# Kernel optimization log

Hardware: AMD Instinct MI355X
Metric: run time of the kernel (lower is better)

## Reference

```python
"""One inference step of a hybrid streaming encoder trunk (DEPTH layers, Hymba-style parallel head groups).

Each layer:
  h = RMSNorm(x); p = h @ w_in (ONE combined projection, columns split among head groups)
  group A (8 q heads / 2 kv heads, head_dim 64): sliding-window GQA with per-head QK RMS-norm, rotary (theta 1e4),
          learned per-head attention sinks; chunk-causal window = own 64-frame chunk + the 2 previous whole chunks
          (WINDOW=128 rounded up to whole chunks), evaluated in banded chunk blocks.
  group B (8 heads x 64): RWKV-7 time mixing (token shift on the projected group columns, data-dependent decay,
          in-context learning rate a, vector-valued generalised delta-rule state update, per-head GroupNorm, r*k bonus,
          low-rank sigmoid gate), per-token recurrence via lax.scan.
  x = x + concat(A, B) @ w_out   (ONE output projection)
  x = x + relu(RMSNorm(x) @ w_up)^2 @ w_down

Inputs:
  x_prompt (BATCH, SEQ, D_MODEL), positions 0..SEQ-1, no history
  x_sample (DEC_BATCH, DEC_SEQ, D_MODEL), positions PAST_LEN..PAST_LEN+DEC_SEQ-1
  cache_attn_k, cache_attn_v (DEPTH, DEC_BATCH, min(WINDOW, PAST_LEN), ATT_KV_HEADS, HEAD_DIM): newest K (post norm+rope) / V rows
  state_rwkv_wkv (DEPTH, DEC_BATCH, RWKV_HEADS, RWKV_N, RWKV_N): RWKV-7 state S[value, key]
  state_rwkv_shift (DEPTH, DEC_BATCH, RWKV_COLS): last projected RWKV-group row (token-shift buffer)
  followed by weights stacked with a leading DEPTH axis.

Returns (y_prompt, y_sample,
  prompt_k (DEPTH, BATCH, min(WINDOW, SEQ), ATT_KV_HEADS, HEAD_DIM), prompt_v (same),
  prompt_wkv (DEPTH, BATCH, RWKV_HEADS, RWKV_N, RWKV_N), prompt_shift (DEPTH, BATCH, RWKV_COLS),
  sample_k (DEPTH, DEC_BATCH, DEC_SEQ, ATT_KV_HEADS, HEAD_DIM), sample_v (same),
  sample_wkv (DEPTH, DEC_BATCH, RWKV_HEADS, RWKV_N, RWKV_N), sample_shift (DEPTH, DEC_BATCH, RWKV_COLS)).
"""
import jax, jax.numpy as jnp
from jax import lax

D_MODEL = 1024
BATCH = 32
SEQ = 2048
DEPTH = 1
DEC_BATCH = 32
DEC_SEQ = 16
PAST_LEN = 4096

CHUNK = 64
WINDOW = 128
WIN_CHUNKS = WINDOW // CHUNK
HEAD_DIM = 64
ATT_HEADS = 8
ATT_KV_HEADS = 2
ATT_GROUP = ATT_HEADS // ATT_KV_HEADS
ATT_SCALE = HEAD_DIM ** -0.5
ROPE_THETA = 10000.0
RWKV_HEADS = 8
RWKV_N = 64
RWKV_W = RWKV_HEADS * RWKV_N
DECAY_LORA = 64
AAA_LORA = 64
GATE_LORA = 160
D_FF = 4 * D_MODEL
ATT_Q = ATT_HEADS * HEAD_DIM
ATT_KV = ATT_KV_HEADS * HEAD_DIM
ATT_COLS = ATT_Q + 2 * ATT_KV
RWKV_COLS = 3 * RWKV_W + DECAY_LORA + AAA_LORA + GATE_LORA
IN_COLS = ATT_COLS + RWKV_COLS
MIX_W = ATT_Q + RWKV_W
RWKV_SPLITS = (RWKV_W, 2 * RWKV_W, 3 * RWKV_W, 3 * RWKV_W + DECAY_LORA, 3 * RWKV_W + DECAY_LORA + AAA_LORA)
NORM_EPS = 1e-6
GN_EPS = 64e-5


def _rms(x, g, eps=NORM_EPS):
    xf = x.astype(jnp.float32)
    y = xf * lax.rsqrt(jnp.mean(xf * xf, axis=-1, keepdims=True) + eps)
    return (y * g.astype(jnp.float32)).astype(x.dtype)


def _rope(x, pos):
    half = HEAD_DIM // 2
    inv = ROPE_THETA ** (-jnp.arange(half, dtype=jnp.float32) / half)
    ang = pos.astype(jnp.float32)[:, None] * inv[None, :]
    cos = jnp.cos(ang)[:, None, :]
    sin = jnp.sin(ang)[:, None, :]
    xf = x.astype(jnp.float32)
    x1, x2 = xf[..., :half], xf[..., half:]
    return jnp.concatenate([x1 * cos - x2 * sin, x2 * cos + x1 * sin], axis=-1).astype(x.dtype)


def _sink_probs(s, sink):
    m = jnp.maximum(jnp.max(s, axis=-1), sink)
    p = jnp.exp(s - m[..., None])
    denom = jnp.sum(p, axis=-1) + jnp.exp(sink - m)
    return p / denom[..., None]


def _swa_prompt(q, k, v, sinks):
    B, S = q.shape[:2]
    nc = S // CHUNK
    span = (WIN_CHUNKS + 1) * CHUNK
    qb = q.reshape(B, nc, CHUNK, ATT_KV_HEADS, ATT_GROUP, HEAD_DIM)
    pad = ((0, 0), (WIN_CHUNKS * CHUNK, 0), (0, 0), (0, 0))
    kp = jnp.pad(k, pad).reshape(B, nc + WIN_CHUNKS, CHUNK, ATT_KV_HEADS, HEAD_DIM)
    vp = jnp.pad(v, pad).reshape(B, nc + WIN_CHUNKS, CHUNK, ATT_KV_HEADS, HEAD_DIM)
    kb = jnp.concatenate([kp[:, j:j + nc] for j in range(WIN_CHUNKS + 1)], axis=2)
    vb = jnp.concatenate([vp[:, j:j + nc] for j in range(WIN_CHUNKS + 1)], axis=2)
    s = jnp.einsum('bnqkgd,bnskd->bnkgqs', qb, kb, preferred_element_type=jnp.float32) * ATT_SCALE
    key_chunk = jnp.arange(nc)[:, None] + jnp.arange(span)[None, :] // CHUNK - WIN_CHUNKS
    s = jnp.where((key_chunk >= 0)[None, :, None, None, None, :], s, -jnp.inf)
    sink = sinks.reshape(ATT_KV_HEADS, ATT_GROUP)[:, :, None].astype(jnp.float32)
    pr = _sink_probs(s, sink)
    o = jnp.einsum('bnkgqs,bnskd->bnqkgd', pr.astype(vb.dtype), vb, preferred_element_type=jnp.float32)
    return o.reshape(B, S, ATT_Q).astype(q.dtype)


def _swa_sample(q, k_all, v_all, sinks):
    B, T = q.shape[:2]
    qg = q.reshape(B, T, ATT_KV_HEADS, ATT_GROUP, HEAD_DIM)
    s = jnp.einsum('btkgd,bskd->bkgts', qg, k_all, preferred_element_type=jnp.float32) * ATT_SCALE
    sink = sinks.reshape(ATT_KV_HEADS, ATT_GROUP)[:, :, None].astype(jnp.float32)
    pr = _sink_probs(s, sink)
    o = jnp.einsum('bkgts,bskd->btkgd', pr.astype(v_all.dtype), v_all, preferred_element_type=jnp.float32)
    return o.reshape(B, T, ATT_Q).astype(q.dtype)


def _wkv_scan(r, w, k, v, a, b, s0):
    def step(S, inp):
        r_t, w_t, k_t, v_t, a_t, b_t = inp
        sa = jnp.einsum('bhij,bhj->bhi', S, a_t)
        S = S * w_t[:, :, None, :] + sa[..., None] * b_t[:, :, None, :] + v_t[..., None] * k_t[:, :, None, :]
        y = jnp.einsum('bhij,bhj->bhi', S, r_t)
        return S, y
    xs = tuple(jnp.moveaxis(t, 1, 0) for t in (r, w, k, v, a, b))
    s_last, ys = lax.scan(step, s0.astype(jnp.float32), xs)
    return jnp.moveaxis(ys, 0, 1), s_last


def _rwkv(p_rw, shift_prev, wkv0, shift_mu, decay_w0, decay_w2, iclr_a0, iclr_a2, gate_g2,
          k_k, k_a, r_k, lnx_g, lnx_b):
    B, T = p_rw.shape[:2]
    f32 = jnp.float32
    prev = jnp.concatenate([shift_prev[:, None, :].astype(p_rw.dtype), p_rw[:, :-1]], axis=1)
    xs = p_rw + (prev - p_rw) * shift_mu
    r, k, v, wd, ad, gd = jnp.split(xs, RWKV_SPLITS, axis=-1)
    w = -jax.nn.softplus(-(decay_w0 + jnp.tanh(wd) @ decay_w2)) - 0.5
    a = jax.nn.sigmoid(iclr_a0 + ad @ iclr_a2)
    g = jax.nn.sigmoid(gd) @ gate_g2
    heads = lambda t: t.reshape(B, T, RWKV_HEADS, RWKV_N).astype(f32)
    kk = heads(k * k_k)
    kk = kk / jnp.maximum(jnp.sqrt(jnp.sum(kk * kk, axis=-1, keepdims=True)), 1e-12)
    k = k * (1 + (a - 1) * k_a)
    rh, kh, vh, ah = heads(r), heads(k), heads(v), heads(a)
    decay = jnp.exp(-jnp.exp(heads(w)))
    y, wkv = _wkv_scan(rh, decay, kh, vh, -kk, kk * ah, wkv0)
    mu = jnp.mean(y, axis=-1, keepdims=True)
    var = jnp.mean(jnp.square(y - mu), axis=-1, keepdims=True)
    y = ((y - mu) * lax.rsqrt(var + GN_EPS)).reshape(B, T, RWKV_W) * lnx_g.astype(f32) + lnx_b.astype(f32)
    bonus = jnp.sum(rh * kh * r_k.astype(f32), axis=-1, keepdims=True) * vh
    y = (y + bonus.reshape(B, T, RWKV_W)) * g.astype(f32)
    return y.astype(p_rw.dtype), wkv, p_rw[:, -1]


def _layer(x, pos, k_past, v_past, shift_prev, wkv0, ln1_g, w_in, q_norm_g, k_norm_g, attn_sinks,
           shift_mu, decay_w0, decay_w2, iclr_a0, iclr_a2, gate_g2, k_k, k_a, r_k, lnx_g, lnx_b,
           w_out, ln2_g, w_up, w_down):
    B, T, _ = x.shape
    h = _rms(x, ln1_g)
    p = h @ w_in
    q, k, v, p_rw = jnp.split(p, (ATT_Q, ATT_Q + ATT_KV, ATT_COLS), axis=-1)
    q = _rope(_rms(q.reshape(B, T, ATT_HEADS, HEAD_DIM), q_norm_g), pos)
    k = _rope(_rms(k.reshape(B, T, ATT_KV_HEADS, HEAD_DIM), k_norm_g), pos)
    v = v.reshape(B, T, ATT_KV_HEADS, HEAD_DIM)
    if k_past is None:
        att = _swa_prompt(q, k, v, attn_sinks)
        rows = min(WINDOW, T)
        new_k, new_v = k[:, T - rows:], v[:, T - rows:]
    else:
        k_all = jnp.concatenate([k_past.astype(k.dtype), k], axis=1)
        v_all = jnp.concatenate([v_past.astype(v.dtype), v], axis=1)
        att = _swa_sample(q, k_all, v_all, attn_sinks)
        new_k, new_v = k, v
    rw, wkv, shift_last = _rwkv(p_rw, shift_prev, wkv0, shift_mu, decay_w0, decay_w2, iclr_a0, iclr_a2,
                                gate_g2, k_k, k_a, r_k, lnx_g, lnx_b)
    x = x + jnp.concatenate([att, rw], axis=-1) @ w_out
    u = jax.nn.relu(_rms(x, ln2_g) @ w_up)
    x = x + (u * u) @ w_down
    return x, new_k, new_v, wkv, shift_last


def setup_inputs(seed: int = 0) -> dict:
    key = jax.random.key(seed)
    ks = iter(jax.random.split(key, 32))
    nrm = lambda shape, scale: jax.random.normal(next(ks), shape, jnp.float32) * scale
    L = DEPTH
    kv_rows = min(WINDOW, PAST_LEN)
    return {
        'x_prompt': nrm((BATCH, SEQ, D_MODEL), 1.0),
        'x_sample': nrm((DEC_BATCH, DEC_SEQ, D_MODEL), 1.0),
        'cache_attn_k': nrm((L, DEC_BATCH, kv_rows, ATT_KV_HEADS, HEAD_DIM), 1.0),
        'cache_attn_v': nrm((L, DEC_BATCH, kv_rows, ATT_KV_HEADS, HEAD_DIM), 1.0),
        'state_rwkv_wkv': nrm((L, DEC_BATCH, RWKV_HEADS, RWKV_N, RWKV_N), 0.3),
        'state_rwkv_shift': nrm((L, DEC_BATCH, RWKV_COLS), 1.0),
        'ln1_g': 1.0 + nrm((L, D_MODEL), 0.02),
        'w_in': nrm((L, D_MODEL, IN_COLS), D_MODEL ** -0.5),
        'q_norm_g': 1.0 + nrm((L, HEAD_DIM), 0.02),
        'k_norm_g': 1.0 + nrm((L, HEAD_DIM), 0.02),
        'attn_sinks': nrm((L, ATT_HEADS), 0.5),
        'shift_mu': jax.random.uniform(next(ks), (L, RWKV_COLS), jnp.float32),
        'decay_w0': -1.0 + nrm((L, RWKV_W), 0.5),
        'decay_w2': nrm((L, DECAY_LORA, RWKV_W), 0.5 * DECAY_LORA ** -0.5),
        'iclr_a0': nrm((L, RWKV_W), 0.3),
        'iclr_a2': nrm((L, AAA_LORA, RWKV_W), 0.5 * AAA_LORA ** -0.5),
        'gate_g2': nrm((L, GATE_LORA, RWKV_W), GATE_LORA ** -0.5),
        'k_k': 0.85 + nrm((L, RWKV_W), 0.02),
        'k_a': 1.0 + nrm((L, RWKV_W), 0.02),
        'r_k': nrm((L, RWKV_HEADS, RWKV_N), 0.1),
        'lnx_g': 1.0 + nrm((L, RWKV_W), 0.02),
        'lnx_b': nrm((L, RWKV_W), 0.02),
        'w_out': nrm((L, MIX_W, D_MODEL), MIX_W ** -0.5),
        'ln2_g': 1.0 + nrm((L, D_MODEL), 0.02),
        'w_up': nrm((L, D_MODEL, D_FF), D_MODEL ** -0.5),
        'w_down': nrm((L, D_FF, D_MODEL), D_FF ** -0.5),
    }


def reference(x_prompt, x_sample, cache_attn_k, cache_attn_v, state_rwkv_wkv, state_rwkv_shift,
              ln1_g, w_in, q_norm_g, k_norm_g, attn_sinks, shift_mu, decay_w0, decay_w2, iclr_a0, iclr_a2,
              gate_g2, k_k, k_a, r_k, lnx_g, lnx_b, w_out, ln2_g, w_up, w_down):
    Bp, Tp = x_prompt.shape[:2]
    Bs, Ts = x_sample.shape[:2]
    pos_p = jnp.arange(Tp)
    pos_s = PAST_LEN + jnp.arange(Ts)
    hp, hs = x_prompt, x_sample
    p_k, p_v, p_wkv, p_shift = [], [], [], []
    s_k, s_v, s_wkv, s_shift = [], [], [], []
    for l in range(DEPTH):
        lw = (ln1_g[l], w_in[l], q_norm_g[l], k_norm_g[l], attn_sinks[l], shift_mu[l], decay_w0[l],
              decay_w2[l], iclr_a0[l], iclr_a2[l], gate_g2[l], k_k[l], k_a[l], r_k[l], lnx_g[l], lnx_b[l],
              w_out[l], ln2_g[l], w_up[l], w_down[l])
        zero_shift = jnp.zeros((Bp, RWKV_COLS), hp.dtype)
        zero_wkv = jnp.zeros((Bp, RWKV_HEADS, RWKV_N, RWKV_N), jnp.float32)
        hp, a1, a2, a3, a4 = _layer(hp, pos_p, None, None, zero_shift, zero_wkv, *lw)
        hs, b1, b2, b3, b4 = _layer(hs, pos_s, cache_attn_k[l], cache_attn_v[l], state_rwkv_shift[l],
                                    state_rwkv_wkv[l], *lw)
        p_k.append(a1); p_v.append(a2); p_wkv.append(a3); p_shift.append(a4)
        s_k.append(b1); s_v.append(b2); s_wkv.append(b3); s_shift.append(b4)
    return (hp, hs, jnp.stack(p_k), jnp.stack(p_v), jnp.stack(p_wkv), jnp.stack(p_shift),
            jnp.stack(s_k), jnp.stack(s_v), jnp.stack(s_wkv), jnp.stack(s_shift))
```

## Files before the change

### kernel.hip

```cpp
#include <hip/hip_runtime.h>
#include <hip/hip_cooperative_groups.h>
#include <cstdio>
#include <cstdint>
namespace cg = cooperative_groups;

#ifndef MK_N_LAUNCHES
#define MK_N_LAUNCHES 1
#endif

#define GAS __attribute__((address_space(1)))
#define LAS __attribute__((address_space(3)))
typedef unsigned short bf16_t;
typedef short bf16x8 __attribute__((ext_vector_type(8)));
typedef short s16x4 __attribute__((ext_vector_type(4)));
typedef float f32x2 __attribute__((ext_vector_type(2)));
typedef float f32x4 __attribute__((ext_vector_type(4)));
typedef float f32x16 __attribute__((ext_vector_type(16)));
typedef unsigned u32x2 __attribute__((ext_vector_type(2)));
typedef unsigned u32x4 __attribute__((ext_vector_type(4)));
typedef __bf16 bf16v2 __attribute__((ext_vector_type(2)));
#define DI __device__ __forceinline__

constexpr int D_MODEL = 1024, SEQ = 2048, BATCH = 32, DEC_SEQ = 16;
constexpr int MP = BATCH * SEQ;
constexpr int MS = BATCH * DEC_SEQ;
constexpr int MT = MP + MS;
constexpr int IN_COLS = 2592, IN_PAD = 2816;
constexpr int RW_COLS = 1824, D_FF = 4096;
constexpr int NPOS = SEQ + DEC_SEQ;

constexpr size_t O_PK = 67633152, O_PV = 68157440, O_PW = 68681728, O_PS = 69730304, O_SK = 69788672, O_SV = 69854208, O_SW = 69919744, O_SS = 70968320;

constexpr size_t al256(size_t x) { return (x + 255) & ~(size_t)255; }
constexpr size_t WS_WIN = 0;
constexpr size_t WS_WOUT = WS_WIN + (size_t)IN_PAD * 1024 * 2;
constexpr size_t WS_WUP = WS_WOUT + (size_t)1024 * 1024 * 2;
constexpr size_t WS_WDN = WS_WUP + (size_t)4096 * 1024 * 2;
constexpr size_t WS_W2T = WS_WDN + (size_t)4096 * 1024 * 2;
constexpr size_t WS_A2T = WS_W2T + 512 * 64 * 2;
constexpr size_t WS_G2T = WS_A2T + 512 * 64 * 2;
constexpr size_t WS_ROPE = al256(WS_G2T + 512 * 160 * 2);
constexpr size_t WS_SSQ = al256(WS_ROPE + (size_t)NPOS * 64 * 4);
constexpr size_t WS_X1B = al256(WS_SSQ + (size_t)MT * 16 * 4);
constexpr size_t WS_H = al256(WS_X1B + (size_t)MT * 1024 * 2);
constexpr size_t WS_Q = WS_H + (size_t)MT * 1024 * 2;
constexpr size_t WS_K = WS_Q + (size_t)MT * 512 * 2;
constexpr size_t WS_V = WS_K + (size_t)MT * 128 * 2;
constexpr size_t WS_PRW = WS_V + (size_t)MT * 128 * 2;
constexpr size_t WS_MIX = WS_PRW + (size_t)MT * RW_COLS * 2;
constexpr size_t WS_AEND = WS_MIX + (size_t)MT * 1024 * 2;
constexpr size_t WS_U = WS_H;
static_assert(WS_U + (size_t)MT * 4096 * 2 <= WS_AEND, "U overlay");
constexpr size_t WS_CTL = al256(WS_AEND);
constexpr size_t CTL_BYTES = 16384;
constexpr size_t WS_END = WS_CTL + CTL_BYTES;
static_assert(WS_END <= (size_t)1 << 30, "workspace");

constexpr int LDS_BYTES = 163840;

DI unsigned pk2(float lo, float hi) { f32x2 v = {lo, hi}; return __builtin_bit_cast(unsigned, __builtin_convertvector(v, bf16v2)); }
DI float bf2f(unsigned short b) { return __builtin_bit_cast(float, (unsigned)b << 16); }
DI float bflo(unsigned w) { return __builtin_bit_cast(float, w << 16); }
DI float bfhi(unsigned w) { return __builtin_bit_cast(float, w & 0xffff0000u); }
DI u32x4 pk8(f32x4 a, f32x4 b) { u32x4 w; w.x = pk2(a[0], a[1]); w.y = pk2(a[2], a[3]); w.z = pk2(b[0], b[1]); w.w = pk2(b[2], b[3]); return w; }
DI float wave_sum(float v) {
#pragma unroll
    for (int o = 1; o < 64; o <<= 1) v += __shfl_xor(v, o);
    return v;
}
template <int CTRL> DI float dpp_f(float x) { return __builtin_bit_cast(float, __builtin_amdgcn_mov_dpp(__builtin_bit_cast(int, x), CTRL, 0xf, 0xf, true)); }
DI float quad_sum(float x) { x += dpp_f<0xB1>(x); x += dpp_f<0x4E>(x); return x; }
DI float oct_sum(float x) { x = quad_sum(x); x += dpp_f<0x141>(x); return x; }
#define LDS_WAIT() asm volatile("s_waitcnt lgkmcnt(0)" ::: "memory")

namespace pg8 {
constexpr int BM = 256, BK = 64, HALF = 128, HTB = HALF * BK * 2, STAGE_BYTES = 8 * HTB, NXCD = 8, WGM = 8;
__host__ __device__ __forceinline__ int lds_byte(int r, int c) { const int st = (r >> 4) * 2 + (c >> 5), rr = r & 15, cc = c & 31, ob = rr * 64 + cc * 2; return st * 1024 + (ob ^ (((ob >> 9) & 1) << 5)); }
__host__ __device__ __forceinline__ void stage_rc(int b, int& R, int& C) { const int st = b / 1024, sb = b % 1024, swz = sb ^ (((sb >> 9) & 1) << 5); R = (st >> 1) * 16 + swz / 64; C = (st & 1) * 32 + (swz % 64) / 2; }
struct Unit { int pm, pn; };
struct Gemm { const bf16_t* A; const bf16_t* Bt; int M, N, K; };
struct StaticOrder {
    int nM, nN, nwg, G, c;
    __host__ __device__ void init(int M, int N, int G_, int c_) { nM = M / BM; nN = N / BM; nwg = nM * nN; G = G_; c = c_; }
    __host__ __device__ bool next(int i, Unit& u) const {
        const long L = (long)i * G + c; if (L >= nwg) return false;
        int wgid = (int)L; { const int q = nwg / NXCD, r = nwg % NXCD, xcd = wgid % NXCD, off = wgid / NXCD; wgid = (xcd < r ? xcd * (q + 1) : r * (q + 1) + (xcd - r) * q) + off; }
        const int nig = WGM * nN, gid = wgid / nig, fm = gid * WGM, gsz = (nM - fm) < WGM ? (nM - fm) : WGM;
        u.pm = fm + ((wgid % nig) % gsz); u.pn = (wgid % nig) / gsz; return true;
    }
};
template <class Epi, class Sched, bool ALIGN_EPI = true, bool SP2 = true>
__device__ __forceinline__ void gemm_phase(LAS unsigned char* lds, const Gemm g, const Sched& S, const Epi& E) {
    const int tid = threadIdx.x, wid = __builtin_amdgcn_readfirstlane(tid >> 6), lane = tid & 63, wr = wid >> 2, wc = wid & 3, fr = lane & 15, fq = lane >> 4;
    const int K = g.K, nt = K / BK;
    unsigned voffA[2];
#pragma unroll
    for (int i = 0; i < 2; ++i) { int R, C; stage_rc(tid * 16 + i * 8192, R, C); voffA[i] = (unsigned)(R * K + C) * 2u; }
    const size_t kstep = (size_t)(BK * 2);
    const size_t hstep = (size_t)HALF * K * 2;
    const size_t tstep = 2 * hstep;
    const unsigned ldsw = (unsigned)wid * 1024u;
    const int aoff = lds_byte(wr * 64 + fr, fq * 8), boff = lds_byte(wc * 32 + fr, fq * 8);
#define PG8_SA(b, h) (((b) * 2 + (h)) * HTB)
#define PG8_SB(b, h) ((4 + (b) * 2 + (h)) * HTB)
#define PG8_STAGE(bufoff, gbase, voff) do { _Pragma("unroll") for (int _i = 0; _i < 2; ++_i) \
        __builtin_amdgcn_global_load_lds((const unsigned*)((const char*)(gbase) + (voff)[_i]), (LAS unsigned*)(lds + (bufoff) + ldsw + _i * 8192), 16, 0, 0); } while (0)
#define PG8_LDA(dst, b, h) do { _Pragma("unroll") for (int m = 0; m < 4; ++m) _Pragma("unroll") for (int k = 0; k < 2; ++k) dst[m][k] = *(const LAS bf16x8*)(lds + PG8_SA(b, h) + aoff + m * 2048 + k * 1024); } while (0)
#define PG8_LDB(dst, b, h) do { _Pragma("unroll") for (int n = 0; n < 2; ++n) _Pragma("unroll") for (int k = 0; k < 2; ++k) dst[n][k] = *(const LAS bf16x8*)(lds + PG8_SB(b, h) + boff + n * 2048 + k * 1024); } while (0)
#define PG8_MMA(ai, bj, At, Bt) do { __builtin_amdgcn_s_setprio(1); _Pragma("unroll") for (int m = 0; m < 4; ++m) _Pragma("unroll") for (int n = 0; n < 2; ++n) _Pragma("unroll") for (int k = 0; k < 2; ++k) \
        acc[ai][bj][m][n] = __builtin_amdgcn_mfma_f32_16x16x32_bf16(Bt[n][k], At[m][k], acc[ai][bj][m][n], 0, 0, 0); __builtin_amdgcn_s_setprio(0); } while (0)
#define PG8_WAIT_V(n) asm volatile("s_waitcnt vmcnt(" #n ")" ::: "memory")
#define PG8_WAIT_L(n) asm volatile("s_waitcnt lgkmcnt(" #n ")" ::: "memory")
#define PG8_BAR __builtin_amdgcn_s_barrier()
#define PG8_SCHED __builtin_amdgcn_sched_barrier(0)
    Unit cur, nxt; int ui = 0;
    if (!S.next(0, cur)) return;
    f32x4 acc[2][2][4][2];
#pragma unroll
    for (int a = 0; a < 2; ++a)
#pragma unroll
        for (int b = 0; b < 2; ++b)
#pragma unroll
            for (int m = 0; m < 4; ++m)
#pragma unroll
                for (int n = 0; n < 2; ++n) acc[a][b][m][n] = (f32x4){0.f, 0.f, 0.f, 0.f};
    bf16x8 At[4][2], B0[2][2], B1[2][2];
    const char* cA = (const char*)g.A + (size_t)cur.pm * tstep; const char* cB = (const char*)g.Bt + (size_t)cur.pn * tstep;
    if constexpr (SP2) {
        PG8_STAGE(PG8_SB(0, 0), cB, voffA); PG8_STAGE(PG8_SB(0, 1), cB + hstep, voffA); PG8_STAGE(PG8_SA(0, 0), cA, voffA); PG8_STAGE(PG8_SA(0, 1), cA + hstep, voffA);
        if (wr == 1) PG8_BAR;
        PG8_WAIT_V(2); PG8_BAR;
        PG8_STAGE(PG8_SB(1, 0), cB + kstep, voffA); PG8_STAGE(PG8_SA(1, 0), cA + kstep, voffA); PG8_STAGE(PG8_SB(1, 1), cB + hstep + kstep, voffA);
        PG8_WAIT_V(6); PG8_BAR;
    } else {
        PG8_STAGE(PG8_SB(0, 0), cB, voffA); PG8_STAGE(PG8_SA(0, 0), cA, voffA); PG8_STAGE(PG8_SB(0, 1), cB + hstep, voffA); PG8_STAGE(PG8_SA(0, 1), cA + hstep, voffA);
        if (wr == 1) PG8_BAR;
        PG8_WAIT_V(4); PG8_BAR;
        PG8_STAGE(PG8_SB(1, 0), cB + kstep, voffA); PG8_STAGE(PG8_SA(1, 0), cA + kstep, voffA); PG8_STAGE(PG8_SB(1, 1), cB + hstep + kstep, voffA);
        PG8_WAIT_V(6); PG8_BAR;
    }
    for (;;) {
        const bool has_next = S.next(ui + 1, nxt);
        const char* nA = has_next ? (const char*)g.A + (size_t)nxt.pm * tstep : cA; const char* nB = has_next ? (const char*)g.Bt + (size_t)nxt.pn * tstep : cB;
        for (int t = 0; t < nt; t += 2) {
            const bool last = (t == nt - 2);
            const char* a1 = cA + (size_t)(t + 1) * kstep;
            const char* a2 = last ? nA : cA + (size_t)(t + 2) * kstep; const char* b2 = last ? nB : cB + (size_t)(t + 2) * kstep;
            const char* a3 = a2 + kstep; const char* b3 = b2 + kstep;
            if constexpr (SP2) {
            PG8_LDB(B0, 0, 0); PG8_LDB(B1, 0, 1); PG8_SCHED; PG8_LDA(At, 0, 0); PG8_STAGE(PG8_SA(1, 1), a1 + hstep, voffA);
            PG8_WAIT_V(8); PG8_WAIT_L(0); PG8_BAR; PG8_MMA(0, 0, At, B0); PG8_MMA(0, 1, At, B1); PG8_BAR; PG8_SCHED;
            PG8_LDA(At, 0, 1); PG8_STAGE(PG8_SB(0, 0), b2, voffA); PG8_STAGE(PG8_SB(0, 1), b2 + hstep, voffA); PG8_STAGE(PG8_SA(0, 0), a2, voffA);
            PG8_WAIT_V(8); PG8_WAIT_L(0); PG8_BAR; PG8_MMA(1, 0, At, B0); PG8_MMA(1, 1, At, B1); PG8_BAR; PG8_SCHED;
            PG8_LDB(B0, 1, 0); PG8_LDB(B1, 1, 1); PG8_SCHED; PG8_LDA(At, 1, 0); PG8_STAGE(PG8_SA(0, 1), a2 + hstep, voffA);
            PG8_WAIT_V(8); PG8_WAIT_L(0); PG8_BAR; PG8_MMA(0, 0, At, B0); PG8_MMA(0, 1, At, B1); PG8_BAR; PG8_SCHED;
            PG8_LDA(At, 1, 1); PG8_STAGE(PG8_SB(1, 0), b3, voffA); PG8_STAGE(PG8_SB(1, 1), b3 + hstep, voffA); PG8_STAGE(PG8_SA(1, 0), a3, voffA);
            PG8_WAIT_V(8); PG8_WAIT_L(0); PG8_BAR; PG8_MMA(1, 0, At, B0); PG8_MMA(1, 1, At, B1); PG8_BAR; PG8_SCHED;
            } else {
            PG8_LDB(B0, 0, 0); PG8_SCHED; PG8_LDA(At, 0, 0); PG8_STAGE(PG8_SA(1, 1), a1 + hstep, voffA);
            PG8_WAIT_L(8); PG8_BAR; PG8_WAIT_L(0); PG8_MMA(0, 0, At, B0); PG8_BAR; PG8_SCHED;
            PG8_LDB(B1, 0, 1); PG8_STAGE(PG8_SB(0, 0), b2, voffA);
            PG8_BAR; PG8_WAIT_L(0); PG8_MMA(0, 1, At, B1); PG8_BAR;
            PG8_LDA(At, 0, 1); PG8_STAGE(PG8_SA(0, 0), a2, voffA);
            PG8_BAR; PG8_WAIT_L(0); PG8_MMA(1, 0, At, B0); PG8_BAR; PG8_SCHED;
            PG8_STAGE(PG8_SB(0, 1), b2 + hstep, voffA);
            PG8_WAIT_V(6); PG8_BAR; PG8_MMA(1, 1, At, B1); PG8_BAR;
            PG8_LDB(B0, 1, 0); PG8_SCHED; PG8_LDA(At, 1, 0); PG8_STAGE(PG8_SA(0, 1), a2 + hstep, voffA);
            PG8_WAIT_L(8); PG8_BAR; PG8_WAIT_L(0); PG8_MMA(0, 0, At, B0); PG8_BAR; PG8_SCHED;
            PG8_LDB(B1, 1, 1); PG8_STAGE(PG8_SB(1, 0), b3, voffA);
            PG8_BAR; PG8_WAIT_L(0); PG8_MMA(0, 1, At, B1); PG8_BAR;
            PG8_LDA(At, 1, 1); PG8_STAGE(PG8_SA(1, 0), a3, voffA);
            PG8_BAR; PG8_WAIT_L(0); PG8_MMA(1, 0, At, B0); PG8_BAR; PG8_SCHED;
            PG8_STAGE(PG8_SB(1, 1), b3 + hstep, voffA);
            PG8_WAIT_V(6); PG8_BAR; PG8_MMA(1, 1, At, B1); PG8_BAR;
            }
        }
        if constexpr (ALIGN_EPI) { if (wr == 0) PG8_BAR; }
        E(acc, cur, wr, wc, fr, fq);
        if (!has_next) break;
#pragma unroll
        for (int a = 0; a < 2; ++a)
#pragma unroll
            for (int b = 0; b < 2; ++b)
#pragma unroll
                for (int m = 0; m < 4; ++m)
#pragma unroll
                    for (int n = 0; n < 2; ++n) acc[a][b][m][n] = (f32x4){0.f, 0.f, 0.f, 0.f};
        cur = nxt; cA = nA; cB = nB; ++ui;
        if constexpr (ALIGN_EPI) { if (wr == 1) PG8_BAR; }
    }
    PG8_WAIT_V(0);
    if constexpr (!ALIGN_EPI) { if (wr == 0) PG8_BAR; }
    PG8_BAR;
#undef PG8_SA
#undef PG8_SB
#undef PG8_STAGE
#undef PG8_LDA
#undef PG8_LDB
#undef PG8_MMA
#undef PG8_WAIT_V
#undef PG8_WAIT_L
#undef PG8_BAR
#undef PG8_SCHED
}
}

enum { MAP_NAT = 0, MAP_A = 1, MAP_B = 2 };
DI int rowmap(int mode, int c) {
    if (mode == MAP_NAT) return c;
    if (mode == MAP_A) { const int rem = c & 31; return (c & ~31) + 16 * ((rem >> 2) & 1) + 4 * (rem >> 3) + (rem & 3); }
    const int rem = c & 255; return (c & ~255) + 128 * ((rem >> 5) & 1) + 32 * (rem >> 6) + 16 * ((rem >> 2) & 1) + 4 * ((rem >> 3) & 3) + (rem & 3);
}

struct EpiIn {
    GAS bf16_t* Q; GAS bf16_t* Kb; GAS bf16_t* Vb; GAS bf16_t* PRW; GAS float* out; const GAS float* rope; const GAS float* qg; const GAS float* kg;
    DI void operator()(const f32x4 (&acc)[2][2][4][2], const pg8::Unit& u, int wr, int wc, int fr, int fq) const {
        const int H = u.pn * 4 + wc;
        const int row0 = u.pm * 256 + wr * 64 + fr;
        if (H < 10) {
            const bool isq = H < 8;
            const GAS float* g = isq ? qg : kg;
            f32x4 gv[2][2];
#pragma unroll
            for (int bj = 0; bj < 2; ++bj)
#pragma unroll
                for (int n = 0; n < 2; ++n) gv[bj][n] = *(const GAS f32x4*)(g + 32 * bj + 8 * fq + 4 * n);
#pragma unroll
            for (int ai = 0; ai < 2; ++ai)
#pragma unroll
                for (int m = 0; m < 4; ++m) {
                    const int row = row0 + ai * 128 + m * 16;
                    float ss = 0.f;
#pragma unroll
                    for (int bj = 0; bj < 2; ++bj)
#pragma unroll
                        for (int n = 0; n < 2; ++n) { const f32x4 x = acc[ai][bj][m][n]; ss += (x[0] * x[0] + x[1] * x[1]) + (x[2] * x[2] + x[3] * x[3]); }
                    ss += __shfl_xor(ss, 16); ss += __shfl_xor(ss, 32);
                    float rinv = __builtin_amdgcn_rsqf(ss * (1.f / 64.f) + 1e-6f);
                    if (isq) rinv *= 0.125f;
                    const bool samp = row >= MP;
                    const int rs = row - MP;
                    const int b = samp ? (rs >> 4) : (row >> 11), t = samp ? (rs & 15) : (row & 2047);
                    const int pi = samp ? (SEQ + t) : t;
                    const GAS float* rp = rope + (size_t)pi * 64 + 8 * fq;
                    f32x4 o1[2], o2[2];
#pragma unroll
                    for (int n = 0; n < 2; ++n) {
                        const f32x4 c4 = *(const GAS f32x4*)(rp + 4 * n), s4 = *(const GAS f32x4*)(rp + 32 + 4 * n);
                        const f32x4 x1 = acc[ai][0][m][n] * rinv * gv[0][n], x2 = acc[ai][1][m][n] * rinv * gv[1][n];
                        o1[n] = x1 * c4 - x2 * s4; o2[n] = x2 * c4 + x1 * s4;
                    }
                    if (isq) {
                        GAS bf16_t* qp = Q + (size_t)row * 512 + 64 * H + 8 * fq;
                        *(GAS u32x4*)qp = pk8(o1[0], o1[1]); *(GAS u32x4*)(qp + 32) = pk8(o2[0], o2[1]);
                    } else {
                        const int kvh = H - 8;
                        GAS bf16_t* kp = Kb + (size_t)row * 128 + 64 * kvh + 8 * fq;
                        *(GAS u32x4*)kp = pk8(o1[0], o1[1]); *(GAS u32x4*)(kp + 32) = pk8(o2[0], o2[1]);
                        if (samp || t >= SEQ - 128) {
                            GAS float* op = samp ? out + O_SK + ((size_t)(b * 16 + t) * 2 + kvh) * 64 + 8 * fq : out + O_PK + ((size_t)(b * 128 + (t - (SEQ - 128))) * 2 + kvh) * 64 + 8 * fq;
                            *(GAS f32x4*)op = o1[0]; *(GAS f32x4*)(op + 4) = o1[1]; *(GAS f32x4*)(op + 32) = o2[0]; *(GAS f32x4*)(op + 36) = o2[1];
                        }
                    }
                }
        } else if (H < 12) {
            const int kvh = H - 10;
#pragma unroll
            for (int ai = 0; ai < 2; ++ai)
#pragma unroll
                for (int m = 0; m < 4; ++m) {
                    const int row = row0 + ai * 128 + m * 16;
                    const bool samp = row >= MP;
                    const int rs = row - MP;
                    const int b = samp ? (rs >> 4) : (row >> 11), t = samp ? (rs & 15) : (row & 2047);
                    GAS bf16_t* vp = Vb + (size_t)row * 128 + 64 * kvh + 8 * fq;
                    *(GAS u32x4*)vp = pk8(acc[ai][0][m][0], acc[ai][0][m][1]); *(GAS u32x4*)(vp + 32) = pk8(acc[ai][1][m][0], acc[ai][1][m][1]);
                    if (samp || t >= SEQ - 128) {
                        GAS float* op = samp ? out + O_SV + ((size_t)(b * 16 + t) * 2 + kvh) * 64 + 8 * fq : out + O_PV + ((size_t)(b * 128 + (t - (SEQ - 128))) * 2 + kvh) * 64 + 8 * fq;
                        *(GAS f32x4*)op = acc[ai][0][m][0]; *(GAS f32x4*)(op + 4) = acc[ai][0][m][1]; *(GAS f32x4*)(op + 32) = acc[ai][1][m][0]; *(GAS f32x4*)(op + 36) = acc[ai][1][m][1];
                    }
                }
        } else {
            const int cr0 = (H - 12) * 64 + 8 * fq;
#pragma unroll
            for (int ai = 0; ai < 2; ++ai)
#pragma unroll
                for (int m = 0; m < 4; ++m) {
                    const int row = row0 + ai * 128 + m * 16;
                    const bool samp = row >= MP;
                    const int rs = row - MP;
                    const int b = samp ? (rs >> 4) : (row >> 11), t = samp ? (rs & 15) : (row & 2047);
                    const bool lastrow = samp ? (t == DEC_SEQ - 1) : (t == SEQ - 1);
#pragma unroll
                    for (int bj = 0; bj < 2; ++bj) {
                        const int cr = cr0 + 32 * bj;
                        if (cr < RW_COLS) {
                            *(GAS u32x4*)(PRW + (size_t)row * RW_COLS + cr) = pk8(acc[ai][bj][m][0], acc[ai][bj][m][1]);
                            if (lastrow) { GAS float* op = out + (samp ? O_SS : O_PS) + (size_t)b * RW_COLS + cr; *(GAS f32x4*)op = acc[ai][bj][m][0]; *(GAS f32x4*)(op + 4) = acc[ai][bj][m][1]; }
                        }
                    }
                }
        }
    }
};
struct EpiOut {
    const GAS float* xp; const GAS float* xs; GAS float* out; GAS bf16_t* X1B; GAS float* SSQ;
    DI void operator()(const f32x4 (&acc)[2][2][4][2], const pg8::Unit& u, int wr, int wc, int fr, int fq) const {
        const int row0 = u.pm * 256 + wr * 64 + fr, col0 = u.pn * 256 + wc * 32 + 4 * fq;
        const GAS float* xin = (u.pm < 256) ? xp : xs - (size_t)MP * 1024;
#pragma unroll
        for (int ai = 0; ai < 2; ++ai)
#pragma unroll
            for (int m = 0; m < 4; ++m) {
                const int row = row0 + ai * 128 + m * 16; const size_t off = (size_t)row * 1024 + col0;
                float ss = 0.f;
#pragma unroll
                for (int bj = 0; bj < 2; ++bj)
#pragma unroll
                    for (int n = 0; n < 2; ++n) {
                        const f32x4 o = *(const GAS f32x4*)(xin + off + bj * 128 + n * 16) + acc[ai][bj][m][n];
                        *(GAS f32x4*)(out + off + bj * 128 + n * 16) = o;
                        u32x2 w; w.x = pk2(o[0], o[1]); w.y = pk2(o[2], o[3]);
                        *(GAS u32x2*)(X1B + off + bj * 128 + n * 16) = w;
                        ss += (o[0] * o[0] + o[1] * o[1]) + (o[2] * o[2] + o[3] * o[3]);
                    }
                ss += __shfl_xor(ss, 16); ss += __shfl_xor(ss, 32);
                if (fq == 0) SSQ[(size_t)row * 16 + u.pn * 4 + wc] = ss;
            }
    }
};
struct EpiUp {
    const GAS float* SSQ; GAS bf16_t* U;
    DI void operator()(const f32x4 (&acc)[2][2][4][2], const pg8::Unit& u, int wr, int wc, int fr, int fq) const {
        const int row0 = u.pm * 256 + wr * 64 + fr, col0 = u.pn * 256 + wc * 32 + 8 * fq;
#pragma unroll
        for (int ai = 0; ai < 2; ++ai)
#pragma unroll
            for (int m = 0; m < 4; ++m) {
                const int row = row0 + ai * 128 + m * 16;
                const GAS f32x4* sp = (const GAS f32x4*)(SSQ + (size_t)row * 16);
                const f32x4 a = sp[0], b = sp[1], c = sp[2], d = sp[3];
                const f32x4 t4 = (a + b) + (c + d);
                const float tot = (t4[0] + t4[1]) + (t4[2] + t4[3]);
                const float s2 = 1.0f / (tot * (1.f / 1024.f) + 1e-6f);
#pragma unroll
                for (int bj = 0; bj < 2; ++bj) {
                    f32x4 v0 = acc[ai][bj][m][0], v1 = acc[ai][bj][m][1];
#pragma unroll
                    for (int j = 0; j < 4; ++j) { const float r0 = fmaxf(v0[j], 0.f), r1 = fmaxf(v1[j], 0.f); v0[j] = r0 * r0 * s2; v1[j] = r1 * r1 * s2; }
                    *(GAS u32x4*)(U + (size_t)row * D_FF + col0 + bj * 128) = pk8(v0, v1);
                }
            }
    }
};
struct EpiDown {
    GAS float* out;
    DI void operator()(const f32x4 (&acc)[2][2][4][2], const pg8::Unit& u, int wr, int wc, int fr, int fq) const {
        const int row0 = u.pm * 256 + wr * 64 + fr, col0 = u.pn * 256 + wc * 32 + 4 * fq;
#pragma unroll
        for (int ai = 0; ai < 2; ++ai)
#pragma unroll
            for (int m = 0; m < 4; ++m) {
                const size_t off = (size_t)(row0 + ai * 128 + m * 16) * 1024 + col0;
#pragma unroll
                for (int bj = 0; bj < 2; ++bj)
#pragma unroll
                    for (int n = 0; n < 2; ++n) { GAS float* p = out + off + bj * 128 + n * 16; *(GAS f32x4*)p = *(const GAS f32x4*)p + acc[ai][bj][m][n]; }
            }
    }
};

DI void p0_transpose_item(const GAS float* W, int K, int N, GAS bf16_t* WT, int mode, const GAS float* kscale, LAS float* scr, int item, int lane) {
    const int nblk = N / 32, kb = item / nblk, nb = item % nblk, k0 = 64 * kb, n0 = 32 * nb;
#pragma unroll 8
    for (int i = 0; i < 32; ++i) { const int kk = 2 * i + (lane >> 5); float v = W[(size_t)(k0 + kk) * N + n0 + (lane & 31)]; if (kscale) v *= kscale[k0 + kk]; scr[kk * 33 + (lane & 31)] = v; }
    LDS_WAIT();
    const int c = lane & 7;
#pragma unroll
    for (int j = 0; j < 4; ++j) { const int n = (lane >> 3) + 8 * j; const LAS float* s = scr + (8 * c) * 33 + n;
        u32x4 o; o.x = pk2(s[0 * 33], s[1 * 33]); o.y = pk2(s[2 * 33], s[3 * 33]); o.z = pk2(s[4 * 33], s[5 * 33]); o.w = pk2(s[6 * 33], s[7 * 33]);
        *(GAS u32x4*)(WT + (size_t)rowmap(mode, n0 + n) * K + k0 + 8 * c) = o; }
    LDS_WAIT();
}
DI void sincos_d(double x, double& s, double& c) {
    const double TWO_PI = 6.283185307179586476925287;
    const double n = __builtin_rint(x * (1.0 / TWO_PI));
    const double r = x - n * TWO_PI, r2 = r * r;
    double ps = 1.0, pc = 1.0;
#pragma unroll
    for (int k = 14; k >= 1; --k) { ps = 1.0 - ps * r2 / (double)((2 * k) * (2 * k + 1)); pc = 1.0 - pc * r2 / (double)((2 * k - 1) * (2 * k)); }
    s = r * ps; c = pc;
}

struct Params { const float* in[26]; float* out; unsigned char* ws; int ph_lo, ph_hi; };

DI void phase0(const Params& p, LAS unsigned char* lds, int G) {
    const int tid = threadIdx.x, lane = tid & 63, wave = tid >> 6;
    const int gw = blockIdx.x * 8 + wave, NGW = G * 8;
    LAS float* scr = (LAS float*)(lds + wave * 8704);
    unsigned char* ws = p.ws;
    const GAS float* w_in = (const GAS float*)p.in[7]; const GAS float* w_out = (const GAS float*)p.in[22]; const GAS float* w_up = (const GAS float*)p.in[24]; const GAS float* w_dn = (const GAS float*)p.in[25];
    const GAS float* ln2 = (const GAS float*)p.in[23];
    constexpr int I_IN = 16 * (IN_COLS / 32), I_OUT = 16 * 32, I_UP = 16 * 128, I_DN = 64 * 32, NITEMS = I_IN + I_OUT + I_UP + I_DN;
    for (int it = gw; it < NITEMS; it += NGW) {
        int r = it;
        if (r < I_IN) { p0_transpose_item(w_in, 1024, IN_COLS, (GAS bf16_t*)(ws + WS_WIN), MAP_B, nullptr, scr, r, lane); continue; } r -= I_IN;
        if (r < I_OUT) { p0_transpose_item(w_out, 1024, 1024, (GAS bf16_t*)(ws + WS_WOUT), MAP_NAT, nullptr, scr, r, lane); continue; } r -= I_OUT;
        if (r < I_UP) { p0_transpose_item(w_up, 1024, 4096, (GAS bf16_t*)(ws + WS_WUP), MAP_A, ln2, scr, r, lane); continue; } r -= I_UP;
        p0_transpose_item(w_dn, 4096, 1024, (GAS bf16_t*)(ws + WS_WDN), MAP_NAT, nullptr, scr, r, lane);
    }
    const int gt = blockIdx.x * 512 + tid, NGT = G * 512;
    for (int i = gt; i < (IN_PAD - IN_COLS) * 128; i += NGT) { const int c = IN_COLS + i / 128; *(GAS u32x4*)((GAS bf16_t*)(ws + WS_WIN) + (size_t)rowmap(MAP_B, c) * 1024 + (i % 128) * 8) = (u32x4){0u, 0u, 0u, 0u}; }
    { const GAS float* w2 = (const GAS float*)p.in[13]; const GAS float* a2 = (const GAS float*)p.in[15]; const GAS float* g2 = (const GAS float*)p.in[16];
      GAS bf16_t* W2T = (GAS bf16_t*)(ws + WS_W2T); GAS bf16_t* A2T = (GAS bf16_t*)(ws + WS_A2T); GAS bf16_t* G2T = (GAS bf16_t*)(ws + WS_G2T);
      for (int i = gt; i < 512 * 32; i += NGT) { const int n = i >> 5, k2 = (i & 31) * 2;
          *(GAS unsigned*)(W2T + n * 64 + k2) = pk2(w2[k2 * 512 + n], w2[(k2 + 1) * 512 + n]);
          *(GAS unsigned*)(A2T + n * 64 + k2) = pk2(a2[k2 * 512 + n], a2[(k2 + 1) * 512 + n]); }
      for (int i = gt; i < 512 * 80; i += NGT) { const int n = i / 80, k2 = (i % 80) * 2; *(GAS unsigned*)(G2T + n * 160 + k2) = pk2(g2[k2 * 512 + n], g2[(k2 + 1) * 512 + n]); } }
    { GAS float* rope = (GAS float*)(ws + WS_ROPE);
      for (int i = gt; i < NPOS * 32; i += NGT) { const int pi = i >> 5, f = i & 31; const int pos = pi < SEQ ? pi : 4096 + (pi - SEQ);
          const float inv = (float)exp(-(double)f * (9.210340371976182736 / 32.0));
          const float ang = (float)pos * inv;
          double s, c; sincos_d((double)ang, s, c);
          rope[(size_t)pi * 64 + f] = (float)c; rope[(size_t)pi * 64 + 32 + f] = (float)s; } }
    { const GAS float* g1 = (const GAS float*)p.in[6]; GAS bf16_t* Hh = (GAS bf16_t*)(ws + WS_H);
      f32x4 gv[4];
#pragma unroll
      for (int j = 0; j < 4; ++j) gv[j] = *((const GAS f32x4*)g1 + lane + 64 * j);
      for (int m = gw; m < MT; m += NGW) {
          const GAS float* xrow = (m < MP) ? (const GAS float*)p.in[0] + (size_t)m * 1024 : (const GAS float*)p.in[1] + (size_t)(m - MP) * 1024;
          const GAS f32x4* xr = (const GAS f32x4*)xrow + lane;
          f32x4 v[4]; float s = 0.f;
#pragma unroll
          for (int j = 0; j < 4; ++j) { v[j] = xr[64 * j]; s += (v[j][0] * v[j][0] + v[j][1] * v[j][1]) + (v[j][2] * v[j][2] + v[j][3] * v[j][3]); }
          const float rinv = __builtin_amdgcn_rsqf(wave_sum(s) * (1.f / 1024.f) + 1e-6f);
          GAS u32x2* o8 = (GAS u32x2*)(Hh + (size_t)m * 1024) + lane;
#pragma unroll
          for (int j = 0; j < 4; ++j) { const f32x4 y = v[j] * rinv * gv[j]; u32x2 w; w.x = pk2(y[0], y[1]); w.y = pk2(y[2], y[3]); o8[64 * j] = w; }
      } }
}

constexpr int KS_STRIDE = 144;
constexpr int VT_STRIDE = 392;
constexpr int VT_OFF = 192 * KS_STRIDE;
#define MFMA32(a, b, c) __builtin_amdgcn_mfma_f32_32x32x16_bf16((a), (b), (c), 0, 0, 0)

DI void attn_store_kv(LAS unsigned char* lds, int row, int ch, u32x4 kv, u32x4 vv) {
    *(LAS u32x4*)(lds + row * KS_STRIDE + ch * 16) = kv;
    LAS unsigned short* vt = (LAS unsigned short*)(lds + VT_OFF + (8 * ch) * VT_STRIDE + row * 2);
    const unsigned w[4] = {vv.x, vv.y, vv.z, vv.w};
#pragma unroll
    for (int i = 0; i < 4; ++i) { vt[(2 * i) * (VT_STRIDE / 2)] = (unsigned short)(w[i] & 0xffffu); vt[(2 * i + 1) * (VT_STRIDE / 2)] = (unsigned short)(w[i] >> 16); }
}
DI void attn_wave(LAS unsigned char* lds, const GAS bf16_t* qptr  , GAS bf16_t* optr, float sink, int kt0, int nkt, bool mask_last_half, bool do_store, int lane) {
    const int r = lane & 31, h = lane >> 5;
    bf16x8 qf[4];
#pragma unroll
    for (int ks = 0; ks < 4; ++ks) qf[ks] = *(const GAS bf16x8*)(qptr + 16 * ks + 8 * h);
    f32x16 st[6];
#pragma unroll
    for (int kt = 0; kt < 6; ++kt) {
#pragma unroll
        for (int i = 0; i < 16; ++i) st[kt][i] = 0.f;
        if (kt >= kt0 && kt < nkt) {
#pragma unroll
            for (int ks = 0; ks < 4; ++ks) { const bf16x8 kf = *(const LAS bf16x8*)(lds + (32 * kt + r) * KS_STRIDE + (16 * ks + 8 * h) * 2); st[kt] = MFMA32(kf, qf[ks], st[kt]); }
        }
    }
    float mx = sink;
#pragma unroll
    for (int kt = 0; kt < 6; ++kt) if (kt >= kt0 && kt < nkt) {
#pragma unroll
        for (int i = 0; i < 16; ++i) { const bool dead = mask_last_half && kt == nkt - 1 && i >= 8; if (!dead) mx = fmaxf(mx, st[kt][i]); }
    }
    mx = fmaxf(mx, __shfl_xor(mx, 32));
    float l = 0.f;
#pragma unroll
    for (int kt = 0; kt < 6; ++kt) if (kt >= kt0 && kt < nkt) {
#pragma unroll
        for (int i = 0; i < 16; ++i) { const bool dead = mask_last_half && kt == nkt - 1 && i >= 8; const float pv = dead ? 0.f : __expf(st[kt][i] - mx); st[kt][i] = pv; l += pv; }
    }
    l += __shfl_xor(l, 32);
    const float inv = 1.0f / (l + __expf(sink - mx));
    f32x16 ot[2];
#pragma unroll
    for (int dt = 0; dt < 2; ++dt)
#pragma unroll
        for (int i = 0; i < 16; ++i) ot[dt][i] = 0.f;
#pragma unroll
    for (int kt = 0; kt < 6; ++kt) if (kt >= kt0 && kt < nkt) {
#pragma unroll
        for (int s = 0; s < 2; ++s) {
            u32x4 pw; pw.x = pk2(st[kt][8 * s], st[kt][8 * s + 1]); pw.y = pk2(st[kt][8 * s + 2], st[kt][8 * s + 3]); pw.z = pk2(st[kt][8 * s + 4], st[kt][8 * s + 5]); pw.w = pk2(st[kt][8 * s + 6], st[kt][8 * s + 7]);
            const bf16x8 pf = __builtin_bit_cast(bf16x8, pw);
#pragma unroll
            for (int dt = 0; dt < 2; ++dt) {
                const LAS unsigned char* vp = lds + VT_OFF + (32 * dt + r) * VT_STRIDE + (32 * kt + 16 * s + 4 * h) * 2;
                const u32x2 v0 = *(const LAS u32x2*)vp, v1 = *(const LAS u32x2*)(vp + 16);
                u32x4 vw; vw.x = v0.x; vw.y = v0.y; vw.z = v1.x; vw.w = v1.y;
                ot[dt] = MFMA32(__builtin_bit_cast(bf16x8, vw), pf, ot[dt]);
            }
        }
    }
    if (do_store) {
#pragma unroll
        for (int dt = 0; dt < 2; ++dt)
#pragma unroll
            for (int rg = 0; rg < 4; ++rg) {
                u32x2 w; w.x = pk2(ot[dt][4 * rg] * inv, ot[dt][4 * rg + 1] * inv); w.y = pk2(ot[dt][4 * rg + 2] * inv, ot[dt][4 * rg + 3] * inv);
                *(GAS u32x2*)(optr + 32 * dt + 8 * rg + 4 * h) = w;
            }
    }
}
DI void attn_phase(const Params& p, LAS unsigned char* lds, int G) {
    const int tid = threadIdx.x, lane = tid & 63, wid = __builtin_amdgcn_readfirstlane(tid >> 6);
    unsigned char* ws = p.ws;
    const GAS bf16_t* Q = (const GAS bf16_t*)(ws + WS_Q); const GAS bf16_t* Kb = (const GAS bf16_t*)(ws + WS_K); const GAS bf16_t* Vb = (const GAS bf16_t*)(ws + WS_V);
    GAS bf16_t* MIX = (GAS bf16_t*)(ws + WS_MIX);
    const GAS float* sinks = (const GAS float*)p.in[10];
    constexpr int NPI = BATCH * 32 * 2, NSI = BATCH * 2;
    for (int it = blockIdx.x; it < NPI + NSI; it += G) {
        __syncthreads();
        if (it < NPI) {
            const int g = it & 1, n = (it >> 1) & 31, b = it >> 6;
            const int kt0 = n >= 2 ? 0 : (2 - n) * 2;
            const int krow0 = b * SEQ + 64 * (n - 2);
#pragma unroll
            for (int i = 0; i < 3; ++i) {
                const int cid = tid + 512 * i, row = cid >> 3, ch = cid & 7;
                if (row >= 32 * kt0) {
                    const size_t go = (size_t)(krow0 + row) * 128 + 64 * g + 8 * ch;
                    attn_store_kv(lds, row, ch, *(const GAS u32x4*)(Kb + go), *(const GAS u32x4*)(Vb + go));
                }
            }
            __syncthreads();
            const int hq = 4 * g + (wid >> 1);
            const int qrow = b * SEQ + 64 * n + 32 * (wid & 1) + (lane & 31);
            attn_wave(lds, Q + (size_t)qrow * 512 + 64 * hq, MIX + (size_t)qrow * 1024 + 64 * hq, sinks[hq], kt0, 6, false, true, lane);
        } else {
            const int si = it - NPI, g = si & 1, b = si >> 1;
            const GAS float* ck = (const GAS float*)p.in[2]; const GAS float* cv = (const GAS float*)p.in[3];
#pragma unroll
            for (int i = 0; i < 3; ++i) {
                const int cid = tid + 512 * i, row = cid >> 3, ch = cid & 7;
                if (row < 160) {
                    u32x4 kv = {0u, 0u, 0u, 0u}, vv = {0u, 0u, 0u, 0u};
                    if (row < 128) {
                        const size_t go = ((size_t)(b * 128 + row) * 2 + g) * 64 + 8 * ch;
                        kv = pk8(*(const GAS f32x4*)(ck + go), *(const GAS f32x4*)(ck + go + 4)); vv = pk8(*(const GAS f32x4*)(cv + go), *(const GAS f32x4*)(cv + go + 4));
                    } else if (row < 144) {
                        const size_t go = (size_t)(MP + b * 16 + (row - 128)) * 128 + 64 * g + 8 * ch;
                        kv = *(const GAS u32x4*)(Kb + go); vv = *(const GAS u32x4*)(Vb + go);
                    }
                    attn_store_kv(lds, row, ch, kv, vv);
                }
            }
            __syncthreads();
            if (wid < 4) {
                const int hq = 4 * g + wid;
                const int qrow = MP + b * 16 + (lane & 15);
                attn_wave(lds, Q + (size_t)qrow * 512 + 64 * hq, MIX + (size_t)qrow * 1024 + 64 * hq, sinks[hq], 0, 5, true, (lane & 31) < 16, lane);
            }
        }
    }
    __syncthreads();
}

constexpr int NHELP = 6;
constexpr int SL_AQ = 0, AQ_STR = 136;
constexpr int SL_GH = SL_AQ + 32 * AQ_STR, GH_STR = 48;
constexpr int SL_VT = SL_GH + 32 * GH_STR, T_STR = 48;
constexpr int SL_KT = SL_VT + 64 * T_STR;
constexpr int SL_BT = SL_KT + 64 * T_STR, BT_STR = 40;
constexpr int SL_WV = SL_BT + 64 * BT_STR;
constexpr int SL_PB = SL_WV + 256;
constexpr int SL_BON = SL_PB + 16 * 128 * 2;
constexpr int SLOT_BYTES = SL_BON + 64;
constexpr int RW_SLOTS = 0;
constexpr int RW_LW2 = RW_SLOTS + NHELP * SLOT_BYTES;
constexpr int RW_LA2 = RW_LW2 + 64 * 144;
constexpr int RW_LG2 = RW_LA2 + 64 * 144;
constexpr int RW_CV = RW_LG2 + 64 * 336;
constexpr int RW_MUL = RW_CV + 10 * 64 * 4;
constexpr int RW_FLG = RW_MUL + 288 * 4;
constexpr int RW_END = RW_FLG + 3 * 8 * 4;
static_assert(RW_END <= LDS_BYTES - 16, "rwkv LDS");
enum { CV_W0 = 0, CV_A0, CV_KK, CV_KA, CV_RK, CV_LG, CV_LB, CV_MR, CV_MK, CV_MV };
#define MFMA16(a, b, c) __builtin_amdgcn_mfma_f32_16x16x32_bf16((a), (b), (c), 0, 0, 0)

struct RwSeq { const GAS bf16_t* prw; const GAS float* shift0; const GAS float* wkv0; GAS float* wkv_out; GAS bf16_t* mix; int ntok; int h; };

DI void unpk8(u32x4 w, float (&o)[8]) { o[0] = bflo(w.x); o[1] = bfhi(w.x); o[2] = bflo(w.y); o[3] = bfhi(w.y); o[4] = bflo(w.z); o[5] = bfhi(w.z); o[6] = bflo(w.w); o[7] = bfhi(w.w); }
DI unsigned dpp_shr1_u(unsigned x) { return (unsigned)__builtin_amdgcn_update_dpp(0, (int)x, 0x111, 0xf, 0xf, true); }
template <int CTRL> DI float dpp_shr_f(float x) { return __builtin_bit_cast(float, __builtin_amdgcn_update_dpp(0, __builtin_bit_cast(int, x), CTRL, 0xf, 0xf, true)); }
DI void flag_wait(volatile LAS unsigned* f, unsigned v) { unsigned sp = 0; while (*f < v) { __builtin_amdgcn_s_sleep(1); if (++sp > (1u << 24)) break; } asm volatile("" ::: "memory"); }
DI void flag_set(volatile LAS unsigned* f, unsigned v, int ln) { asm volatile("s_waitcnt vmcnt(0) lgkmcnt(0)" ::: "memory"); if (ln == 0) *f = v; }
DI bf16x8 pack8f(const float (&x)[8]) { u32x4 w; w.x = pk2(x[0], x[1]); w.y = pk2(x[2], x[3]); w.z = pk2(x[4], x[5]); w.w = pk2(x[6], x[7]); return __builtin_bit_cast(bf16x8, w); }

DI void rw_helper_chunk(LAS unsigned char* lds, const RwSeq& sq, int m, unsigned k, int hw, int ln_) {
    int ln = ln_; asm volatile("" : "+v"(ln));
    const int tk = ln & 15, q = ln >> 4, t = 16 * m + tk;
    LAS unsigned char* sl = lds + RW_SLOTS + hw * SLOT_BYTES;
    const LAS float* CV = (const LAS float*)(lds + RW_CV);
    const LAS float* MUL = (const LAS float*)(lds + RW_MUL);
    volatile LAS unsigned* FLG = (volatile LAS unsigned*)(lds + RW_FLG);
    const GAS bf16_t* prow = sq.prw + (size_t)t * RW_COLS;
    const bool tk0 = tk == 0;
    const GAS bf16_t* pprev = prow - RW_COLS;
    const bool gprev = tk0 && t > 0, sprev = tk0 && t == 0 && sq.shift0 != nullptr;
#define RW_LOAD_L(KS, CUR, BND) do { CUR = *(const GAS u32x4*)(prow + 1536 + 32 * (KS) + 8 * q); BND = (u32x4){0u, 0u, 0u, 0u}; \
        if (gprev) BND = *(const GAS u32x4*)(pprev + 1536 + 32 * (KS) + 8 * q); \
        else if (sprev) { const GAS float* sp_ = sq.shift0 + 1536 + 32 * (KS) + 8 * q; BND = pk8(*(const GAS f32x4*)sp_, *(const GAS f32x4*)(sp_ + 4)); } } while (0)
#define RW_ACT(KS, CUR, BND, OUT) do { u32x4 pw_; pw_.x = dpp_shr1_u(CUR.x); pw_.y = dpp_shr1_u(CUR.y); pw_.z = dpp_shr1_u(CUR.z); pw_.w = dpp_shr1_u(CUR.w); \
        if (tk0) pw_ = BND; float c_[8], pv_[8], xs_[8]; unpk8(CUR, c_); unpk8(pw_, pv_); \
        const f32x4 m0_ = *(const LAS f32x4*)(MUL + 32 * (KS) + 8 * q), m1_ = *(const LAS f32x4*)(MUL + 32 * (KS) + 8 * q + 4); \
        _Pragma("unroll") for (int j = 0; j < 8; ++j) { const float x_ = c_[j] + (pv_[j] - c_[j]) * (j < 4 ? m0_[j] : m1_[j - 4]); \
            if ((KS) < 2) xs_[j] = 1.0f - 2.0f * __builtin_amdgcn_rcpf(__expf(2.0f * x_) + 1.0f); else if ((KS) < 4) xs_[j] = x_; else xs_[j] = __builtin_amdgcn_rcpf(1.0f + __expf(-x_)); } \
        OUT = pack8f(xs_); } while (0)
    f32x4 aw[4], aa[4], ag[4];
    f32x4 rr[4], kx[4];
    u32x2 vvp[4];
    float ssq = 0.f;
    {
        u32x4 lraw[4], lbnd[4]; u32x2 rraw[3][4], rbnd[3][4];
#pragma unroll
        for (int ks = 0; ks < 4; ++ks) RW_LOAD_L(ks, lraw[ks], lbnd[ks]);
#pragma unroll
        for (int w = 0; w < 3; ++w)
#pragma unroll
            for (int ct = 0; ct < 4; ++ct) {
                const int col = w * 512 + 64 * sq.h + 16 * ct + 4 * q;
                rraw[w][ct] = *(const GAS u32x2*)(prow + col); rbnd[w][ct] = (u32x2){0u, 0u};
                if (gprev) rbnd[w][ct] = *(const GAS u32x2*)(pprev + col);
                else if (sprev) { const f32x4 x = *(const GAS f32x4*)(sq.shift0 + col); u32x2 o; o.x = pk2(x[0], x[1]); o.y = pk2(x[2], x[3]); rbnd[w][ct] = o; }
            }
        bf16x8 f[4];
#pragma unroll
        for (int ks = 0; ks < 4; ++ks) RW_ACT(ks, lraw[ks], lbnd[ks], f[ks]);
#pragma unroll
        for (int ct = 0; ct < 4; ++ct) {
            const int wrow = 16 * ct + tk;
            f32x4 x = {0.f, 0.f, 0.f, 0.f}, y = x;
#pragma unroll
            for (int ks = 0; ks < 2; ++ks) {
                x = MFMA16(*(const LAS bf16x8*)(lds + RW_LW2 + wrow * 144 + (32 * ks + 8 * q) * 2), f[ks], x);
                y = MFMA16(*(const LAS bf16x8*)(lds + RW_LA2 + wrow * 144 + (32 * ks + 8 * q) * 2), f[2 + ks], y);
            }
            aw[ct] = x; aa[ct] = y;
        }
#pragma unroll
        for (int ct = 0; ct < 4; ++ct) {
            const int c = 16 * ct + 4 * q;
#pragma unroll
            for (int w = 0; w < 3; ++w) {
                u32x2 pw; pw.x = dpp_shr1_u(rraw[w][ct].x); pw.y = dpp_shr1_u(rraw[w][ct].y);
                if (tk0) pw = rbnd[w][ct];
                const f32x4 cu = (f32x4){bflo(rraw[w][ct].x), bfhi(rraw[w][ct].x), bflo(rraw[w][ct].y), bfhi(rraw[w][ct].y)};
                const f32x4 pr = (f32x4){bflo(pw.x), bfhi(pw.x), bflo(pw.y), bfhi(pw.y)};
                const f32x4 mu = *(const LAS f32x4*)(CV + (CV_MR + w) * 64 + c);
                const f32x4 xs = cu + (pr - cu) * mu;
                if (w == 0) rr[ct] = xs; else if (w == 1) kx[ct] = xs; else { u32x2 o; o.x = pk2(xs[0], xs[1]); o.y = pk2(xs[2], xs[3]); vvp[ct] = o; }
            }
            const f32x4 kkr = kx[ct] * *(const LAS f32x4*)(CV + CV_KK * 64 + c);
            ssq += (kkr[0] * kkr[0] + kkr[1] * kkr[1]) + (kkr[2] * kkr[2] + kkr[3] * kkr[3]);
        }
    }
    asm volatile("" ::: "memory");
    {
        u32x4 lraw[5], lbnd[5];
#pragma unroll
        for (int ks = 0; ks < 5; ++ks) RW_LOAD_L(4 + ks, lraw[ks], lbnd[ks]);
        bf16x8 f[5];
#pragma unroll
        for (int ks = 0; ks < 5; ++ks) RW_ACT(4 + ks, lraw[ks], lbnd[ks], f[ks]);
#pragma unroll
        for (int ct = 0; ct < 4; ++ct) {
            const int wrow = 16 * ct + tk;
            f32x4 z = {0.f, 0.f, 0.f, 0.f};
#pragma unroll
            for (int ks = 0; ks < 5; ++ks) z = MFMA16(*(const LAS bf16x8*)(lds + RW_LG2 + wrow * 336 + (32 * ks + 8 * q) * 2), f[ks], z);
            ag[ct] = z;
        }
    }
#undef RW_LOAD_L
#undef RW_ACT
    ssq += __shfl_xor(ssq, 16); ssq += __shfl_xor(ssq, 32);
    const float kinv = 1.0f / fmaxf(sqrtf(ssq), 1e-12f);
    flag_wait(FLG + 16 + hw, k);
    u32x2 fa2[4], fb2[4], fk2[4], fr2[4];
    u32x2 Bbp[4], Kbp[4];
    float bon = 0.f;
#pragma unroll
    for (int ct = 0; ct < 4; ++ct) {
        const int c = 16 * ct + 4 * q;
        const f32x4 w0 = *(const LAS f32x4*)(CV + CV_W0 * 64 + c), a0 = *(const LAS f32x4*)(CV + CV_A0 * 64 + c), kkc = *(const LAS f32x4*)(CV + CV_KK * 64 + c),
                    kac = *(const LAS f32x4*)(CV + CV_KA * 64 + c), rkc = *(const LAS f32x4*)(CV + CV_RK * 64 + c);
        f32x4 Bb, Kb, Wc, xa, xb, xk, xr;
#pragma unroll
        for (int j = 0; j < 4; ++j) {
            const float z = -(w0[j] + aw[ct][j]);
            const float sp = fmaxf(z, 0.f) + __logf(1.0f + __expf(-fabsf(z)));
            const float lw = -__expf(-sp - 0.5f);
            float cl = lw;
            cl += dpp_shr_f<0x111>(cl); cl += dpp_shr_f<0x112>(cl); cl += dpp_shr_f<0x114>(cl); cl += dpp_shr_f<0x118>(cl);
            const float clC = __shfl(cl, (ln & 48) | 15);
            const float E = __expf(cl), Einv = __builtin_amdgcn_rcpf(E), Em1 = __expf(cl - lw), WC = __expf(clC);
            const float sg = __builtin_amdgcn_rcpf(1.0f + __expf(-(a0[j] + aa[ct][j])));
            const float kp = kx[ct][j] * (1.0f + (sg - 1.0f) * kac[j]);
            const float ah = kx[ct][j] * kkc[j] * kinv;
            const float bt = ah * sg * Einv, kt = kp * Einv;
            xa[j] = -ah * Em1; xb[j] = bt; xk[j] = kt; xr[j] = rr[ct][j] * E;
            Bb[j] = bt * WC; Kb[j] = kt * WC; Wc[j] = WC;
            bon += rr[ct][j] * kp * rkc[j];
        }
        { u32x2 o; o.x = pk2(xa[0], xa[1]); o.y = pk2(xa[2], xa[3]); fa2[ct] = o; o.x = pk2(xb[0], xb[1]); o.y = pk2(xb[2], xb[3]); fb2[ct] = o;
          o.x = pk2(xk[0], xk[1]); o.y = pk2(xk[2], xk[3]); fk2[ct] = o; o.x = pk2(xr[0], xr[1]); o.y = pk2(xr[2], xr[3]); fr2[ct] = o;
          o.x = pk2(Bb[0], Bb[1]); o.y = pk2(Bb[2], Bb[3]); Bbp[ct] = o; o.x = pk2(Kb[0], Kb[1]); o.y = pk2(Kb[2], Kb[3]); Kbp[ct] = o; }
        if (tk0) *(LAS f32x4*)(sl + SL_WV + c * 4) = Wc;
        { u32x2 gw; gw.x = pk2(ag[ct][0], ag[ct][1]); gw.y = pk2(ag[ct][2], ag[ct][3]);
          *(LAS u32x2*)(sl + SL_PB + tk * 256 + c * 2) = gw; *(LAS u32x2*)(sl + SL_PB + tk * 256 + 128 + c * 2) = vvp[ct]; }
        { const unsigned aw2[2] = {fa2[ct].x, fa2[ct].y}, rw2[2] = {fr2[ct].x, fr2[ct].y};
#pragma unroll
          for (int j = 0; j < 4; ++j) { const int sh = (j & 1) * 16;
              *(LAS unsigned short*)(sl + SL_VT + (c + j) * T_STR + tk * 2) = (unsigned short)(aw2[j >> 1] >> sh);
              *(LAS unsigned short*)(sl + SL_KT + (c + j) * T_STR + tk * 2) = (unsigned short)(rw2[j >> 1] >> sh); } }
    }
    bon += __shfl_xor(bon, 16); bon += __shfl_xor(bon, 32);
    if (q == 0) *(LAS float*)(sl + SL_BON + tk * 4) = bon;
    f32x4 Mab, Mak, Mbr, Mkr;
    { u32x4 w_;
#define RW_FR(P, KS) (w_.x = P[2 * (KS)].x, w_.y = P[2 * (KS)].y, w_.z = P[2 * (KS) + 1].x, w_.w = P[2 * (KS) + 1].y, __builtin_bit_cast(bf16x8, w_))
      const bf16x8 fa0 = RW_FR(fa2, 0), fa1 = RW_FR(fa2, 1), fb0 = RW_FR(fb2, 0), fb1 = RW_FR(fb2, 1), fk0 = RW_FR(fk2, 0), fk1 = RW_FR(fk2, 1), fr0 = RW_FR(fr2, 0), fr1 = RW_FR(fr2, 1);
#undef RW_FR
      const f32x4 z = {0.f, 0.f, 0.f, 0.f};
      Mab = MFMA16(fb1, fa1, MFMA16(fb0, fa0, z)); Mak = MFMA16(fk1, fa1, MFMA16(fk0, fa0, z));
      Mbr = MFMA16(fb1, fr1, MFMA16(fb0, fr0, z)); Mkr = MFMA16(fk1, fr1, MFMA16(fk0, fr0, z)); }
#pragma unroll
    for (int j = 0; j < 4; ++j) { const int s_ = 4 * q + j; if (s_ >= tk) { Mab[j] = 0.f; Mak[j] = 0.f; } if (s_ > tk) { Mbr[j] = 0.f; Mkr[j] = 0.f; } }
    LAS float* MabL = (LAS float*)(sl + SL_AQ); LAS float* MakL = MabL + 256; LAS float* MbrL = MabL + 512; LAS float* TNL = MabL + 768;
#pragma unroll
    for (int j = 0; j < 4; ++j) { const int o_ = (4 * q + j) * 16 + tk; MabL[o_] = Mab[j]; MakL[o_] = Mak[j]; MbrL[o_] = Mbr[j]; }
    LDS_WAIT();
    float Y[16];
#pragma unroll
    for (int s_ = 15; s_ >= 0; --s_) {
        float acc = (s_ == tk) ? 1.0f : 0.0f;
        if (s_ < 15) {
            const LAS float* row = MabL + s_ * 16;
            float mrow[16];
#pragma unroll
            for (int g4 = (s_ + 1) / 4; g4 < 4; ++g4) { const f32x4 x = *(const LAS f32x4*)(row + 4 * g4); mrow[4 * g4] = x[0]; mrow[4 * g4 + 1] = x[1]; mrow[4 * g4 + 2] = x[2]; mrow[4 * g4 + 3] = x[3]; }
#pragma unroll
            for (int u = s_ + 1; u < 16; ++u) acc += Y[u] * mrow[u];
        }
        Y[s_] = acc;
    }
    if (q == 0) {
#pragma unroll
        for (int s_ = 0; s_ < 16; ++s_) TNL[s_ * 16 + tk] = Y[s_];
    }
    LDS_WAIT();
    float mbc[16];
#pragma unroll
    for (int u = 0; u < 16; ++u) mbc[u] = MbrL[u * 16 + tk];
    f32x4 Nq;
#pragma unroll
    for (int j = 0; j < 4; ++j) {
        const LAS float* row = TNL + (4 * q + j) * 16; float acc = 0.f;
#pragma unroll
        for (int g4 = 0; g4 < 4; ++g4) { const f32x4 x = *(const LAS f32x4*)(row + 4 * g4); acc += (x[0] * mbc[4 * g4] + x[1] * mbc[4 * g4 + 1]) + (x[2] * mbc[4 * g4 + 2] + x[3] * mbc[4 * g4 + 3]); }
        Nq[j] = acc;
    }
    LDS_WAIT();
#pragma unroll
    for (int j = 0; j < 4; ++j) TNL[(4 * q + j) * 16 + tk] = Nq[j];
    LDS_WAIT();
    float Nc[16];
#pragma unroll
    for (int u = 0; u < 16; ++u) Nc[u] = TNL[u * 16 + tk];
    f32x4 Gq, Hq;
#pragma unroll
    for (int j = 0; j < 4; ++j) {
        const LAS float* row = MakL + (4 * q + j) * 16; float ag_ = 0.f, ah_ = 0.f;
#pragma unroll
        for (int g4 = 0; g4 < 4; ++g4) { const f32x4 x = *(const LAS f32x4*)(row + 4 * g4);
            ag_ += (x[0] * Y[4 * g4] + x[1] * Y[4 * g4 + 1]) + (x[2] * Y[4 * g4 + 2] + x[3] * Y[4 * g4 + 3]);
            ah_ += (x[0] * Nc[4 * g4] + x[1] * Nc[4 * g4 + 1]) + (x[2] * Nc[4 * g4 + 2] + x[3] * Nc[4 * g4 + 3]); }
        Gq[j] = ag_; Hq[j] = ah_ + Mkr[j];
    }
    bf16x8 bA, bQ;
    { float xa[8], xq[8];
#pragma unroll
      for (int e = 0; e < 8; ++e) {
          xa[e] = (q == 2) ? Y[e] : ((q == 3) ? Y[8 + e] : 0.f);
          xq[e] = (q == 2) ? Nc[e] : ((q == 3) ? Nc[8 + e] : (((q << 3) + e == tk) ? 1.0f : 0.f));
      }
      bA = pack8f(xa); bQ = pack8f(xq); }
    f32x4 dA[4], dQ[4];
#pragma unroll
    for (int ct = 0; ct < 4; ++ct) {
        const int crow = 16 * ct + tk;
        const bf16x8 af = *(const LAS bf16x8*)(sl + ((q < 2) ? SL_KT : SL_VT) + crow * T_STR + (q & 1) * 16);
        const f32x4 z = {0.f, 0.f, 0.f, 0.f};
        dA[ct] = MFMA16(af, bA, z); dQ[ct] = MFMA16(af, bQ, z);
    }
    LDS_WAIT();
#pragma unroll
    for (int ct = 0; ct < 4; ++ct) {
        u32x2 o; o.x = pk2(dA[ct][0], dA[ct][1]); o.y = pk2(dA[ct][2], dA[ct][3]); *(LAS u32x2*)(sl + SL_AQ + tk * AQ_STR + (16 * ct + 4 * q) * 2) = o;
        o.x = pk2(dQ[ct][0], dQ[ct][1]); o.y = pk2(dQ[ct][2], dQ[ct][3]); *(LAS u32x2*)(sl + SL_AQ + (16 + tk) * AQ_STR + (16 * ct + 4 * q) * 2) = o;
    }
    { u32x2 o; o.x = pk2(Gq[0], Gq[1]); o.y = pk2(Gq[2], Gq[3]); *(LAS u32x2*)(sl + SL_GH + tk * GH_STR + (4 * q) * 2) = o;
      o.x = pk2(Hq[0], Hq[1]); o.y = pk2(Hq[2], Hq[3]); *(LAS u32x2*)(sl + SL_GH + (16 + tk) * GH_STR + (4 * q) * 2) = o; }
#pragma unroll
    for (int ct = 0; ct < 4; ++ct) {
        const unsigned bw[2] = {Bbp[ct].x, Bbp[ct].y}, kw[2] = {Kbp[ct].x, Kbp[ct].y};
        const unsigned vw[2] = {vvp[ct].x, vvp[ct].y};
#pragma unroll
        for (int j = 0; j < 4; ++j) {
            const int c = 16 * ct + 4 * q + j; const int sh = (j & 1) * 16;
            *(LAS unsigned short*)(sl + SL_BT + c * BT_STR + tk * 2) = (unsigned short)(bw[j >> 1] >> sh);
            *(LAS unsigned short*)(sl + SL_KT + c * T_STR + tk * 2) = (unsigned short)(kw[j >> 1] >> sh);
            *(LAS unsigned short*)(sl + SL_VT + c * T_STR + tk * 2) = (unsigned short)(vw[j >> 1] >> sh);
        }
    }
    flag_set(FLG + hw, k + 1, ln);
}
DI void rw_post_chunk(LAS unsigned char* lds, const RwSeq& sq, int m, int hw, int lane_) {
    int lane = lane_; asm volatile("" : "+v"(lane));
    LAS unsigned char* sl = lds + RW_SLOTS + hw * SLOT_BYTES;
    const int tk = lane >> 2, cq = lane & 3, c0 = 16 * cq, t = 16 * m + tk;
    const LAS float* yb = (const LAS float*)(sl + SL_AQ) + tk * 64 + c0;
    const LAS float* CV = (const LAS float*)(lds + RW_CV);
    f32x4 y[4]; float s = 0.f;
#pragma unroll
    for (int i = 0; i < 4; ++i) { y[i] = *(const LAS f32x4*)(yb + 4 * i); s += (y[i][0] + y[i][1]) + (y[i][2] + y[i][3]); }
    const float mu = quad_sum(s) * (1.f / 64.f);
    float qv = 0.f;
#pragma unroll
    for (int i = 0; i < 4; ++i) { y[i] = y[i] - mu; qv += (y[i][0] * y[i][0] + y[i][1] * y[i][1]) + (y[i][2] * y[i][2] + y[i][3] * y[i][3]); }
    const float rs = __builtin_amdgcn_rsqf(quad_sum(qv) * (1.f / 64.f) + 64e-5f);
    const float bon = *(const LAS float*)(sl + SL_BON + tk * 4);
    const LAS bf16_t* pbp = (const LAS bf16_t*)(sl + SL_PB) + tk * 128 + c0;
    float g[16], v[16];
    { float t8[8]; unpk8(*(const LAS u32x4*)pbp, t8);
#pragma unroll
      for (int j = 0; j < 8; ++j) g[j] = t8[j];
      unpk8(*(const LAS u32x4*)(pbp + 8), t8);
#pragma unroll
      for (int j = 0; j < 8; ++j) g[8 + j] = t8[j];
      unpk8(*(const LAS u32x4*)(pbp + 64), t8);
#pragma unroll
      for (int j = 0; j < 8; ++j) v[j] = t8[j];
      unpk8(*(const LAS u32x4*)(pbp + 72), t8);
#pragma unroll
      for (int j = 0; j < 8; ++j) v[8 + j] = t8[j]; }
    f32x4 o[4];
#pragma unroll
    for (int i = 0; i < 4; ++i) {
        const f32x4 lg = *(const LAS f32x4*)(CV + CV_LG * 64 + c0 + 4 * i), lb = *(const LAS f32x4*)(CV + CV_LB * 64 + c0 + 4 * i);
#pragma unroll
        for (int j = 0; j < 4; ++j) o[i][j] = ((y[i][j] * rs) * lg[j] + lb[j] + v[4 * i + j] * bon) * g[4 * i + j];
    }
    GAS bf16_t* op = sq.mix + (size_t)t * 1024 + 512 + 64 * sq.h + c0;
    *(GAS u32x4*)op = pk8(o[0], o[1]); *(GAS u32x4*)(op + 8) = pk8(o[2], o[3]);
}
DI bf16x8 pack_acc8(const f32x16& x, int s2) {
    u32x4 w;
    if (s2 == 0) { w.x = pk2(x[0], x[1]); w.y = pk2(x[2], x[3]); w.z = pk2(x[4], x[5]); w.w = pk2(x[6], x[7]); }
    else { w.x = pk2(x[8], x[9]); w.y = pk2(x[10], x[11]); w.z = pk2(x[12], x[13]); w.w = pk2(x[14], x[15]); }
    return __builtin_bit_cast(bf16x8, w);
}
DI void rwkv_phase(const Params& p, LAS unsigned char* lds, int G) {
    const int tid_ = threadIdx.x, lane = tid_ & 63, wid = __builtin_amdgcn_readfirstlane(tid_ >> 6);
    unsigned char* ws = p.ws;
    volatile LAS unsigned* FLG = (volatile LAS unsigned*)(lds + RW_FLG);
    for (int it = blockIdx.x; it < 2 * BATCH * 8; it += G) {
        const bool samp = it >= BATCH * 8;
        const int bh = samp ? it - BATCH * 8 : it, b = bh >> 3, h = bh & 7;
        RwSeq sq;
        const int row0 = samp ? MP + b * DEC_SEQ : b * SEQ;
        sq.prw = (const GAS bf16_t*)(ws + WS_PRW) + (size_t)row0 * RW_COLS;
        sq.mix = (GAS bf16_t*)(ws + WS_MIX) + (size_t)row0 * 1024;
        sq.shift0 = samp ? (const GAS float*)p.in[5] + (size_t)b * RW_COLS : nullptr;
        sq.wkv0 = samp ? (const GAS float*)p.in[4] + (size_t)bh * 4096 : nullptr;
        sq.wkv_out = (GAS float*)p.out + (samp ? O_SW : O_PW) + (size_t)bh * 4096;
        sq.ntok = samp ? DEC_SEQ : SEQ; sq.h = h;
        const int NC = sq.ntok / 16;
        __syncthreads();
        int td = tid_; asm volatile("" : "+v"(td));
        { const GAS bf16_t* W2T = (const GAS bf16_t*)(ws + WS_W2T) + (size_t)(64 * h) * 64; const GAS bf16_t* A2T = (const GAS bf16_t*)(ws + WS_A2T) + (size_t)(64 * h) * 64;
          const GAS bf16_t* G2T = (const GAS bf16_t*)(ws + WS_G2T) + (size_t)(64 * h) * 160;
          { const int row = td >> 3, ch = td & 7;
            *(LAS u32x4*)(lds + RW_LW2 + row * 144 + ch * 16) = *(const GAS u32x4*)(W2T + row * 64 + ch * 8);
            *(LAS u32x4*)(lds + RW_LA2 + row * 144 + ch * 16) = *(const GAS u32x4*)(A2T + row * 64 + ch * 8); }
          for (int i = td; i < 64 * 20; i += 512) { const int row = i / 20, ch = i % 20; *(LAS u32x4*)(lds + RW_LG2 + row * 336 + ch * 16) = *(const GAS u32x4*)(G2T + row * 160 + ch * 8); }
          LAS float* CV = (LAS float*)(lds + RW_CV);
          if (td < 64) {
              const int c = 64 * h + td;
              CV[CV_W0 * 64 + td] = ((const GAS float*)p.in[12])[c]; CV[CV_A0 * 64 + td] = ((const GAS float*)p.in[14])[c];
              CV[CV_KK * 64 + td] = ((const GAS float*)p.in[17])[c]; CV[CV_KA * 64 + td] = ((const GAS float*)p.in[18])[c];
              CV[CV_RK * 64 + td] = ((const GAS float*)p.in[19])[c]; CV[CV_LG * 64 + td] = ((const GAS float*)p.in[20])[c];
              CV[CV_LB * 64 + td] = ((const GAS float*)p.in[21])[c];
              const GAS float* mu = (const GAS float*)p.in[11];
              CV[CV_MR * 64 + td] = mu[c]; CV[CV_MK * 64 + td] = mu[512 + c]; CV[CV_MV * 64 + td] = mu[1024 + c];
          }
          if (td >= 64 && td < 64 + 288) ((LAS float*)(lds + RW_MUL))[td - 64] = ((const GAS float*)p.in[11])[1536 + td - 64];
          if (td >= 384 && td < 384 + 24) FLG[td - 384] = 0u;
        }
        __syncthreads();
        if (wid == 0) {
            int ln = lane; asm volatile("" : "+v"(ln));
            const int r = ln & 31, hh = ln >> 5;
            f32x16 St[2][2];
#pragma unroll
            for (int jt = 0; jt < 2; ++jt)
#pragma unroll
                for (int nt = 0; nt < 2; ++nt)
#pragma unroll
                    for (int g4 = 0; g4 < 4; ++g4) {
                        f32x4 x = {0.f, 0.f, 0.f, 0.f};
                        if (sq.wkv0) x = *(const GAS f32x4*)(sq.wkv0 + (size_t)(32 * nt + r) * 64 + 32 * jt + 8 * g4 + 4 * hh);
                        St[jt][nt][4 * g4] = x[0]; St[jt][nt][4 * g4 + 1] = x[1]; St[jt][nt][4 * g4 + 2] = x[2]; St[jt][nt][4 * g4 + 3] = x[3];
                    }
            for (int m = 0; m < NC; ++m) {
                const int hw = m % NHELP; const unsigned k = (unsigned)(m / NHELP);
                LAS unsigned char* sl = lds + RW_SLOTS + hw * SLOT_BYTES;
                flag_wait(FLG + hw, k + 1);
                f32x16 P1[2];
#pragma unroll
                for (int nt = 0; nt < 2; ++nt)
#pragma unroll
                    for (int i = 0; i < 16; ++i) P1[nt][i] = 0.f;
#pragma unroll
                for (int jt = 0; jt < 2; ++jt)
#pragma unroll
                    for (int s2 = 0; s2 < 2; ++s2) {
                        const LAS unsigned char* ap = sl + SL_AQ + r * AQ_STR + (32 * jt + 16 * s2 + 4 * hh) * 2;
                        const u32x2 a0 = *(const LAS u32x2*)ap, a1 = *(const LAS u32x2*)(ap + 16);
                        u32x4 aw_; aw_.x = a0.x; aw_.y = a0.y; aw_.z = a1.x; aw_.w = a1.y;
                        const bf16x8 af = __builtin_bit_cast(bf16x8, aw_);
#pragma unroll
                        for (int nt = 0; nt < 2; ++nt) P1[nt] = MFMA32(af, pack_acc8(St[jt][nt], s2), P1[nt]);
                    }
                bf16x8 vf[2];
                { const bf16x8 gf = *(const LAS bf16x8*)(sl + SL_GH + r * GH_STR + hh * 16);
#pragma unroll
                  for (int nt = 0; nt < 2; ++nt) { vf[nt] = *(const LAS bf16x8*)(sl + SL_VT + (32 * nt + r) * T_STR + hh * 16); P1[nt] = MFMA32(gf, vf[nt], P1[nt]); } }
#pragma unroll
                for (int jt = 0; jt < 2; ++jt) {
                    const LAS unsigned char* bp = sl + SL_BT + (32 * jt + r) * BT_STR + (4 * hh) * 2;
                    const u32x2 b0 = *(const LAS u32x2*)bp, b1 = *(const LAS u32x2*)(bp + 16);
                    u32x4 bw_; bw_.x = b0.x; bw_.y = b0.y; bw_.z = b1.x; bw_.w = b1.y;
                    const bf16x8 bf_ = __builtin_bit_cast(bf16x8, bw_);
                    const bf16x8 kf_ = *(const LAS bf16x8*)(sl + SL_KT + (32 * jt + r) * T_STR + hh * 16);
                    f32x4 wv[4];
#pragma unroll
                    for (int g4 = 0; g4 < 4; ++g4) wv[g4] = *(const LAS f32x4*)(sl + SL_WV + (32 * jt + 8 * g4 + 4 * hh) * 4);
#pragma unroll
                    for (int nt = 0; nt < 2; ++nt) {
                        f32x16 c_;
#pragma unroll
                        for (int i = 0; i < 16; ++i) c_[i] = St[jt][nt][i] * wv[i >> 2][i & 3];
                        c_ = MFMA32(bf_, pack_acc8(P1[nt], 0), c_);
                        St[jt][nt] = MFMA32(kf_, vf[nt], c_);
                    }
                }
                asm volatile("s_waitcnt lgkmcnt(0)" ::: "memory");
#pragma unroll
                for (int nt = 0; nt < 2; ++nt)
#pragma unroll
                    for (int i = 8; i < 16; ++i) { const int t_ = (i & 3) + 8 * ((i >> 2) & 1) + 4 * hh; *(LAS float*)(sl + SL_AQ + (t_ * 64 + 32 * nt + r) * 4) = P1[nt][i]; }
                flag_set(FLG + 8 + hw, k + 1, ln);
            }
#pragma unroll
            for (int jt = 0; jt < 2; ++jt)
#pragma unroll
                for (int nt = 0; nt < 2; ++nt)
#pragma unroll
                    for (int g4 = 0; g4 < 4; ++g4)
                        *(GAS f32x4*)(sq.wkv_out + (size_t)(32 * nt + r) * 64 + 32 * jt + 8 * g4 + 4 * hh) = (f32x4){St[jt][nt][4 * g4], St[jt][nt][4 * g4 + 1], St[jt][nt][4 * g4 + 2], St[jt][nt][4 * g4 + 3]};
        } else if (wid < 7) {
            int ln = lane; asm volatile("" : "+v"(ln));
            const int hw = wid - 1;
            unsigned k = 0;
            for (int m = hw; m < NC; m += NHELP, ++k) rw_helper_chunk(lds, sq, m, k, hw, ln);
        } else {
            int ln = lane; asm volatile("" : "+v"(ln));
            for (int m = 0; m < NC; ++m) {
                const int hw = m % NHELP; const unsigned k = (unsigned)(m / NHELP);
                flag_wait(FLG + 8 + hw, k + 1);
                rw_post_chunk(lds, sq, m, hw, ln);
                flag_set(FLG + 16 + hw, k + 1, ln);
            }
        }
    }
    __syncthreads();
}

#define XB_TMO      128
#define XB_XCNT(j)  (256  + 64 * (j))
#define XB_XSUB(j)  (1280 + 64 * (j))
#define XB_XGEN(j)  (2304 + 64 * (j))
#define XB_TOP      3328
#define XB_TOPGEN   3392
#define XCD_BAR_WORDS 3456
#define XB_SPIN_CAP (1u << 18)

__device__ __forceinline__ unsigned xb_ld(unsigned* p)              { return __hip_atomic_load(p, __ATOMIC_RELAXED, __HIP_MEMORY_SCOPE_AGENT); }
__device__ __forceinline__ unsigned xb_add(unsigned* p, unsigned v) { return __hip_atomic_fetch_add(p, v, __ATOMIC_RELAXED, __HIP_MEMORY_SCOPE_AGENT); }
__device__ __forceinline__ unsigned xb_xcc_id() { return (unsigned)__builtin_amdgcn_s_getreg((3 << 11) | 20) & 0xFu; }
#define XB_SPIN(cond, bar) do { unsigned _sp = 0; while (cond) { __builtin_amdgcn_s_sleep(1); \
    if ((++_sp & 255u) == 0u) { if (xb_ld(&(bar)[XB_TMO])) break; if (_sp > XB_SPIN_CAP) { atomicAdd(&(bar)[XB_TMO], 1u); break; } } } } while (0)

struct XcdBarrier {
    unsigned* bar; unsigned x;
    volatile LAS unsigned* st;
};

__device__ __forceinline__ XcdBarrier xcd_barrier_post(unsigned* bar, volatile LAS unsigned* st) {
    XcdBarrier b; b.bar = bar; b.x = xb_xcc_id(); b.st = st;
    if (threadIdx.x == 0) (void)xb_add(&bar[XB_XCNT(b.x)], 1u);
    return b;
}
__device__ __forceinline__ void xcd_barrier_complete(unsigned* bar, unsigned x, unsigned& nloc, unsigned& nx) {
    const unsigned G = gridDim.x * gridDim.y * gridDim.z;
    unsigned sum, cnt, mine, sp = 0u;
    for (;;) {
        sum = 0u; cnt = 0u; mine = 0u;
#pragma unroll
        for (unsigned j = 0; j < 16; ++j) { const unsigned c = xb_ld(&bar[XB_XCNT(j)]); sum += c; cnt += (c > 0u) ? 1u : 0u; mine = (j == x) ? c : mine; }
        if (sum == G) break;
        __builtin_amdgcn_s_sleep(1);
        if ((++sp & 255u) == 0u) { if (xb_ld(&bar[XB_TMO])) break; if (sp > XB_SPIN_CAP) { atomicAdd(&bar[XB_TMO], 1u); break; } }
    }
    nloc = mine > 0u ? mine : 1u; nx = cnt > 0u ? cnt : 1u;
}

__device__ __forceinline__ void xcd_barrier(const XcdBarrier& b) {
    asm volatile("s_waitcnt vmcnt(0)" ::: "memory");
    __syncthreads();
    if (threadIdx.x == 0) {
        unsigned* bar = b.bar;
        __builtin_amdgcn_s_waitcnt(0);
        unsigned nloc = b.st[0], nx = b.st[1];
        if (nloc == 0u) { xcd_barrier_complete(bar, b.x, nloc, nx); b.st[0] = nloc; b.st[1] = nx; }
        const unsigned old = xb_add(&bar[XB_XSUB(b.x)], 1u);
        const unsigned gen = old / nloc;
        if (old + 1u == (gen + 1u) * nloc) {
            __builtin_amdgcn_fence(__ATOMIC_RELEASE, "agent");
            asm volatile("s_waitcnt vmcnt(0)" ::: "memory");
            const unsigned og = xb_add(&bar[XB_TOP], 1u);
            const unsigned tg = og / nx;
            if (og + 1u == (tg + 1u) * nx) xb_add(&bar[XB_TOPGEN], 1u);
            else XB_SPIN(xb_ld(&bar[XB_TOPGEN]) == tg, bar);
            __builtin_amdgcn_fence(__ATOMIC_ACQUIRE, "agent");
            xb_add(&bar[XB_XGEN(b.x)], 1u);
            asm volatile("s_waitcnt vmcnt(0)" ::: "memory");
        } else {
            XB_SPIN(xb_ld(&bar[XB_XGEN(b.x)]) == gen, bar);
            __builtin_amdgcn_fence(__ATOMIC_ACQUIRE, "agent");
            asm volatile("s_waitcnt vmcnt(0)" ::: "memory");
        }
    }
    __syncthreads();
}

__global__ void __launch_bounds__(512, 2) fwd_kernel(Params p) {
    extern __shared__ __attribute__((aligned(16))) unsigned char lds_raw[];
    LAS unsigned char* lds = (LAS unsigned char*)lds_raw;
    const int G = gridDim.x;
    unsigned char* ws = p.ws;
    const int lo = p.ph_lo, hi = p.ph_hi;
#define IN(k) (lo <= (k) && (k) < hi)
    volatile LAS unsigned* bst = (volatile LAS unsigned*)(lds + LDS_BYTES - 16);
    if (threadIdx.x < 4) bst[threadIdx.x] = 0u;
    __syncthreads();
    const XcdBarrier bar = xcd_barrier_post((unsigned*)(ws + WS_CTL), bst);
#define SEAM(k) do { if (IN(k) && IN((k) + 1)) { xcd_barrier(bar); } } while (0)
    if (IN(0)) { phase0(p, lds, G); }
    SEAM(0);
    if (IN(1)) {
        pg8::Gemm g{(const bf16_t*)(ws + WS_H), (const bf16_t*)(ws + WS_WIN), MT, IN_PAD, 1024}; pg8::StaticOrder S; S.init(MT, IN_PAD, G, (int)blockIdx.x);
        EpiIn E{(GAS bf16_t*)(ws + WS_Q), (GAS bf16_t*)(ws + WS_K), (GAS bf16_t*)(ws + WS_V), (GAS bf16_t*)(ws + WS_PRW), (GAS float*)p.out, (const GAS float*)(ws + WS_ROPE), (const GAS float*)p.in[8], (const GAS float*)p.in[9]};
        pg8::gemm_phase<EpiIn, pg8::StaticOrder>(lds, g, S, E);
    }
    SEAM(1);
    if (IN(2)) { attn_phase(p, lds, G); rwkv_phase(p, lds, G); }
    SEAM(2);
    if (IN(3)) {
        pg8::Gemm g{(const bf16_t*)(ws + WS_MIX), (const bf16_t*)(ws + WS_WOUT), MT, 1024, 1024}; pg8::StaticOrder S; S.init(MT, 1024, G, (int)blockIdx.x);
        EpiOut E{(const GAS float*)p.in[0], (const GAS float*)p.in[1], (GAS float*)p.out, (GAS bf16_t*)(ws + WS_X1B), (GAS float*)(ws + WS_SSQ)};
        pg8::gemm_phase<EpiOut, pg8::StaticOrder>(lds, g, S, E);
    }
    SEAM(3);
    if (IN(4)) {
        pg8::Gemm g{(const bf16_t*)(ws + WS_X1B), (const bf16_t*)(ws + WS_WUP), MT, D_FF, 1024}; pg8::StaticOrder S; S.init(MT, D_FF, G, (int)blockIdx.x);
        EpiUp E{(const GAS float*)(ws + WS_SSQ), (GAS bf16_t*)(ws + WS_U)};
        pg8::gemm_phase<EpiUp, pg8::StaticOrder>(lds, g, S, E);
    }
    SEAM(4);
    if (IN(5)) {
        pg8::Gemm g{(const bf16_t*)(ws + WS_U), (const bf16_t*)(ws + WS_WDN), MT, 1024, D_FF}; pg8::StaticOrder S; S.init(MT, 1024, G, (int)blockIdx.x);
        EpiDown E{(GAS float*)p.out};
        pg8::gemm_phase<EpiDown, pg8::StaticOrder>(lds, g, S, E);
    }
#undef IN
#undef SEAM
}

extern "C" void kernel_launch(void* const* d_in, const int* in_sizes, int n_in, void* d_out, int out_size, void* d_ws, size_t ws_size, hipStream_t stream) {
    static int grid = 0;
    if (grid == 0) {
        if (n_in != 26 || ws_size < WS_END) { fprintf(stderr, "kernel_launch: expected 26 inputs and >= %zu bytes of workspace (got %d, %zu)\n", (size_t)WS_END, n_in, ws_size); grid = -1; return; }
        int dev = 0, cus = 0, per_cu = 0;
        hipGetDevice(&dev);
        hipDeviceGetAttribute(&cus, hipDeviceAttributeMultiprocessorCount, dev);
        if (hipFuncSetAttribute((const void*)fwd_kernel, hipFuncAttributeMaxDynamicSharedMemorySize, LDS_BYTES) != hipSuccess) { fprintf(stderr, "kernel_launch: hipFuncSetAttribute failed\n"); grid = -1; return; }
        if (hipOccupancyMaxActiveBlocksPerMultiprocessor(&per_cu, (const void*)fwd_kernel, 512, LDS_BYTES) != hipSuccess || per_cu < 1) { fprintf(stderr, "kernel_launch: occupancy query failed (%d)\n", per_cu); (void)hipGetLastError(); per_cu = 1; }
        grid = cus * per_cu;
        if (grid > 256) grid = 256;
    }
    if (grid < 0) return;
    Params a{};
    for (int i = 0; i < 26; ++i) a.in[i] = (const float*)d_in[i];
    a.out = (float*)d_out; a.ws = (unsigned char*)d_ws;
#if MK_N_LAUNCHES == 1
    a.ph_lo = 0; a.ph_hi = 6;
    if (hipMemsetAsync((char*)d_ws + WS_CTL, 0, CTL_BYTES, stream) != hipSuccess) { fprintf(stderr, "kernel_launch: memset of the barrier words failed\n"); return; }
    hipLaunchKernelGGL(fwd_kernel, dim3(grid), dim3(512), LDS_BYTES, stream, a);
    { const hipError_t e = hipPeekAtLastError(); if (e != hipSuccess) fprintf(stderr, "launch failed: %s (grid %d)\n", hipGetErrorString(e), grid); }
#else
    for (int ph = 0; ph < 6; ++ph) {
        a.ph_lo = ph; a.ph_hi = ph + 1;
        hipLaunchKernelGGL(fwd_kernel, dim3(grid), dim3(512), LDS_BYTES, stream, a);
    }
#endif
}
```

Measured before the change: 2.239 ms.

## Split-K the decode-row tail tiles of out/down GEMMs into fp32 slabs

The decode rows (the tail M tile after the prompt rows) of the output and down projections are now computed as split-K work units (4-way and 16-way) that write fp32 partials to workspace slabs. An extra grid barrier and a finish pass then reduce the slabs, with residual, bf16 cast and row sum-of-squares recomputed for the out projection. This spreads the small tail tile over many workgroups instead of one, to cut the tail imbalance. The change also raises RWKV scan-wave priority, reassigns helper waves, and derives wave ids via mbcnt. It costs extra barriers, slab traffic and workspace.

```diff
diff --git a/kernel.hip b/kernel.hip
--- a/kernel.hip
+++ b/kernel.hip
@@ -53,7 +53,9 @@
 static_assert(WS_U + (size_t)MT * 4096 * 2 <= WS_AEND, "U overlay");
 constexpr size_t WS_CTL = al256(WS_AEND);
 constexpr size_t CTL_BYTES = 16384;
-constexpr size_t WS_END = WS_CTL + CTL_BYTES;
+constexpr int SPLIT_OUT = 4, SPLIT_DN = 16;
+constexpr size_t WS_SLAB = WS_CTL + CTL_BYTES;
+constexpr size_t WS_END = WS_SLAB + (size_t)SPLIT_DN * MS * 1024 * 4;
 static_assert(WS_END <= (size_t)1 << 30, "workspace");
 
 constexpr int LDS_BYTES = 163840;
@@ -72,27 +74,37 @@
 DI float quad_sum(float x) { x += dpp_f<0xB1>(x); x += dpp_f<0x4E>(x); return x; }
 DI float oct_sum(float x) { x = quad_sum(x); x += dpp_f<0x141>(x); return x; }
 #define LDS_WAIT() asm volatile("s_waitcnt lgkmcnt(0)" ::: "memory")
+DI int lane_id() { int x; asm volatile("v_mbcnt_lo_u32_b32 %0, -1, 0\n\tv_mbcnt_hi_u32_b32 %0, -1, %0" : "=v"(x)); return x; }
 
 namespace pg8 {
 constexpr int BM = 256, BK = 64, HALF = 128, HTB = HALF * BK * 2, STAGE_BYTES = 8 * HTB, NXCD = 8, WGM = 8;
 __host__ __device__ __forceinline__ int lds_byte(int r, int c) { const int st = (r >> 4) * 2 + (c >> 5), rr = r & 15, cc = c & 31, ob = rr * 64 + cc * 2; return st * 1024 + (ob ^ (((ob >> 9) & 1) << 5)); }
 __host__ __device__ __forceinline__ void stage_rc(int b, int& R, int& C) { const int st = b / 1024, sb = b % 1024, swz = sb ^ (((sb >> 9) & 1) << 5); R = (st >> 1) * 16 + swz / 64; C = (st & 1) * 32 + (swz % 64) / 2; }
-struct Unit { int pm, pn; };
+struct Unit { int pm, pn, k0, nk, slab; };
 struct Gemm { const bf16_t* A; const bf16_t* Bt; int M, N, K; };
 struct StaticOrder {
-    int nM, nN, nwg, G, c;
-    __host__ __device__ void init(int M, int N, int G_, int c_) { nM = M / BM; nN = N / BM; nwg = nM * nN; G = G_; c = c_; }
+    int nM, nMm, nN, nwg, ntail, S, nkt, G, c;
+    __host__ __device__ void init(int M, int N, int K, int G_, int c_, int Mmain = 0, int S_ = 1) {
+        nM = M / BM; nN = N / BM; nkt = K / BK; G = G_; c = c_;
+        nMm = Mmain ? Mmain / BM : nM; S = S_; nwg = nMm * nN; ntail = (nM - nMm) * nN * S;
+    }
     __host__ __device__ bool next(int i, Unit& u) const {
-        const long L = (long)i * G + c; if (L >= nwg) return false;
-        int wgid = (int)L; { const int q = nwg / NXCD, r = nwg % NXCD, xcd = wgid % NXCD, off = wgid / NXCD; wgid = (xcd < r ? xcd * (q + 1) : r * (q + 1) + (xcd - r) * q) + off; }
-        const int nig = WGM * nN, gid = wgid / nig, fm = gid * WGM, gsz = (nM - fm) < WGM ? (nM - fm) : WGM;
-        u.pm = fm + ((wgid % nig) % gsz); u.pn = (wgid % nig) / gsz; return true;
+        const long L = (long)i * G + c; if (L >= nwg + ntail) return false;
+        const bool tail = L >= nwg;
+        const int e = tail ? (int)(L - nwg) : 0;
+        int wgid = tail ? 0 : (int)L; { const int q = nwg / NXCD, r = nwg % NXCD, xcd = wgid % NXCD, off = wgid / NXCD; wgid = (xcd < r ? xcd * (q + 1) : r * (q + 1) + (xcd - r) * q) + off; }
+        const int nig = WGM * nN, gid = wgid / nig, fm = gid * WGM, gsz = (nMm - fm) < WGM ? (nMm - fm) : WGM;
+        const int mpm = fm + ((wgid % nig) % gsz), mpn = (wgid % nig) / gsz;
+        const int tsl = e % S, tnk = nkt / S;
+        u.pm = tail ? nMm + e / (nN * S) : mpm; u.pn = tail ? (e / S) % nN : mpn;
+        u.slab = tail ? tsl : -1; u.nk = tail ? tnk : nkt; u.k0 = tail ? tsl * tnk : 0;
+        return true;
     }
 };
 template <class Epi, class Sched, bool ALIGN_EPI = true, bool SP2 = true>
-__device__ __forceinline__ void gemm_phase(LAS unsigned char* lds, const Gemm g, const Sched& S, const Epi& E) {
-    const int tid = threadIdx.x, wid = __builtin_amdgcn_readfirstlane(tid >> 6), lane = tid & 63, wr = wid >> 2, wc = wid & 3, fr = lane & 15, fq = lane >> 4;
-    const int K = g.K, nt = K / BK;
+__device__ __forceinline__ void gemm_phase(LAS unsigned char* lds, const Gemm g, const Sched& S, const Epi& E, int kwid) {
+    const int lane = lane_id(), wid = kwid, tid = wid * 64 + lane, wr = wid >> 2, wc = wid & 3, fr = lane & 15, fq = lane >> 4;
+    const int K = g.K;
     unsigned voffA[2];
 #pragma unroll
     for (int i = 0; i < 2; ++i) { int R, C; stage_rc(tid * 16 + i * 8192, R, C); voffA[i] = (unsigned)(R * K + C) * 2u; }
@@ -125,7 +137,7 @@
 #pragma unroll
                 for (int n = 0; n < 2; ++n) acc[a][b][m][n] = (f32x4){0.f, 0.f, 0.f, 0.f};
     bf16x8 At[4][2], B0[2][2], B1[2][2];
-    const char* cA = (const char*)g.A + (size_t)cur.pm * tstep; const char* cB = (const char*)g.Bt + (size_t)cur.pn * tstep;
+    const char* cA = (const char*)g.A + (size_t)cur.pm * tstep + (size_t)cur.k0 * kstep; const char* cB = (const char*)g.Bt + (size_t)cur.pn * tstep + (size_t)cur.k0 * kstep;
     if constexpr (SP2) {
         PG8_STAGE(PG8_SB(0, 0), cB, voffA); PG8_STAGE(PG8_SB(0, 1), cB + hstep, voffA); PG8_STAGE(PG8_SA(0, 0), cA, voffA); PG8_STAGE(PG8_SA(0, 1), cA + hstep, voffA);
         if (wr == 1) PG8_BAR;
@@ -141,7 +153,8 @@
     }
     for (;;) {
         const bool has_next = S.next(ui + 1, nxt);
-        const char* nA = has_next ? (const char*)g.A + (size_t)nxt.pm * tstep : cA; const char* nB = has_next ? (const char*)g.Bt + (size_t)nxt.pn * tstep : cB;
+        const char* nA = has_next ? (const char*)g.A + (size_t)nxt.pm * tstep + (size_t)nxt.k0 * kstep : cA; const char* nB = has_next ? (const char*)g.Bt + (size_t)nxt.pn * tstep + (size_t)nxt.k0 * kstep : cB;
+        const int nt = cur.nk;
         for (int t = 0; t < nt; t += 2) {
             const bool last = (t == nt - 2);
             const char* a1 = cA + (size_t)(t + 1) * kstep;
@@ -303,9 +316,24 @@
         }
     }
 };
+DI void store_slab(GAS float* slab, const f32x4 (&acc)[2][2][4][2], const pg8::Unit& u, int wr, int wc, int fr, int fq) {
+    const int row0 = (u.pm * 256 - MP) + wr * 64 + fr, col0 = u.pn * 256 + wc * 32 + 4 * fq;
+    GAS float* base = slab + (size_t)u.slab * MS * 1024;
+#pragma unroll
+    for (int ai = 0; ai < 2; ++ai)
+#pragma unroll
+        for (int m = 0; m < 4; ++m) {
+            const size_t off = (size_t)(row0 + ai * 128 + m * 16) * 1024 + col0;
+#pragma unroll
+            for (int bj = 0; bj < 2; ++bj)
+#pragma unroll
+                for (int n = 0; n < 2; ++n) *(GAS f32x4*)(base + off + bj * 128 + n * 16) = acc[ai][bj][m][n];
+        }
+}
 struct EpiOut {
-    const GAS float* xp; const GAS float* xs; GAS float* out; GAS bf16_t* X1B; GAS float* SSQ;
+    const GAS float* xp; const GAS float* xs; GAS float* out; GAS bf16_t* X1B; GAS float* SSQ; GAS float* slab;
     DI void operator()(const f32x4 (&acc)[2][2][4][2], const pg8::Unit& u, int wr, int wc, int fr, int fq) const {
+        if (u.slab >= 0) { store_slab(slab, acc, u, wr, wc, fr, fq); return; }
         const int row0 = u.pm * 256 + wr * 64 + fr, col0 = u.pn * 256 + wc * 32 + 4 * fq;
         const GAS float* xin = (u.pm < 256) ? xp : xs - (size_t)MP * 1024;
 #pragma unroll
@@ -354,8 +382,9 @@
     }
 };
 struct EpiDown {
-    GAS float* out;
+    GAS float* out; GAS float* slab;
     DI void operator()(const f32x4 (&acc)[2][2][4][2], const pg8::Unit& u, int wr, int wc, int fr, int fq) const {
+        if (u.slab >= 0) { store_slab(slab, acc, u, wr, wc, fr, fq); return; }
         const int row0 = u.pm * 256 + wr * 64 + fr, col0 = u.pn * 256 + wc * 32 + 4 * fq;
 #pragma unroll
         for (int ai = 0; ai < 2; ++ai)
@@ -394,8 +423,8 @@
 
 struct Params { const float* in[26]; float* out; unsigned char* ws; int ph_lo, ph_hi; };
 
-DI void phase0(const Params& p, LAS unsigned char* lds, int G) {
-    const int tid = threadIdx.x, lane = tid & 63, wave = tid >> 6;
+DI void phase0(const Params& p, LAS unsigned char* lds, int G, int kwid) {
+    const int lane = lane_id(), wave = kwid, tid = wave * 64 + lane;
     const int gw = blockIdx.x * 8 + wave, NGW = G * 8;
     LAS float* scr = (LAS float*)(lds + wave * 8704);
     unsigned char* ws = p.ws;
@@ -512,8 +541,8 @@
             }
     }
 }
-DI void attn_phase(const Params& p, LAS unsigned char* lds, int G) {
-    const int tid = threadIdx.x, lane = tid & 63, wid = __builtin_amdgcn_readfirstlane(tid >> 6);
+DI void attn_phase(const Params& p, LAS unsigned char* lds, int G, int kwid) {
+    const int lane = lane_id(), wid = kwid, tid = wid * 64 + lane;
     unsigned char* ws = p.ws;
     const GAS bf16_t* Q = (const GAS bf16_t*)(ws + WS_Q); const GAS bf16_t* Kb = (const GAS bf16_t*)(ws + WS_K); const GAS bf16_t* Vb = (const GAS bf16_t*)(ws + WS_V);
     GAS bf16_t* MIX = (GAS bf16_t*)(ws + WS_MIX);
@@ -871,8 +900,8 @@
     else { w.x = pk2(x[8], x[9]); w.y = pk2(x[10], x[11]); w.z = pk2(x[12], x[13]); w.w = pk2(x[14], x[15]); }
     return __builtin_bit_cast(bf16x8, w);
 }
-DI void rwkv_phase(const Params& p, LAS unsigned char* lds, int G) {
-    const int tid_ = threadIdx.x, lane = tid_ & 63, wid = __builtin_amdgcn_readfirstlane(tid_ >> 6);
+DI void rwkv_phase(const Params& p, LAS unsigned char* lds, int G, int kwid) {
+    const int wid = kwid;
     unsigned char* ws = p.ws;
     volatile LAS unsigned* FLG = (volatile LAS unsigned*)(lds + RW_FLG);
     for (int it = blockIdx.x; it < 2 * BATCH * 8; it += G) {
@@ -888,7 +917,7 @@
         sq.ntok = samp ? DEC_SEQ : SEQ; sq.h = h;
         const int NC = sq.ntok / 16;
         __syncthreads();
-        int td = tid_; asm volatile("" : "+v"(td));
+        int td = wid * 64 + lane_id(); asm volatile("" : "+v"(td));
         { const GAS bf16_t* W2T = (const GAS bf16_t*)(ws + WS_W2T) + (size_t)(64 * h) * 64; const GAS bf16_t* A2T = (const GAS bf16_t*)(ws + WS_A2T) + (size_t)(64 * h) * 64;
           const GAS bf16_t* G2T = (const GAS bf16_t*)(ws + WS_G2T) + (size_t)(64 * h) * 160;
           { const int row = td >> 3, ch = td & 7;
@@ -910,7 +939,8 @@
         }
         __syncthreads();
         if (wid == 0) {
-            int ln = lane; asm volatile("" : "+v"(ln));
+            __builtin_amdgcn_s_setprio(3);
+            int ln = lane_id(); asm volatile("" : "+v"(ln));
             const int r = ln & 31, hh = ln >> 5;
             f32x16 St[2][2];
 #pragma unroll
@@ -980,13 +1010,14 @@
 #pragma unroll
                     for (int g4 = 0; g4 < 4; ++g4)
                         *(GAS f32x4*)(sq.wkv_out + (size_t)(32 * nt + r) * 64 + 32 * jt + 8 * g4 + 4 * hh) = (f32x4){St[jt][nt][4 * g4], St[jt][nt][4 * g4 + 1], St[jt][nt][4 * g4 + 2], St[jt][nt][4 * g4 + 3]};
-        } else if (wid < 7) {
-            int ln = lane; asm volatile("" : "+v"(ln));
-            const int hw = wid - 1;
+            __builtin_amdgcn_s_setprio(0);
+        } else if (wid != 4) {
+            int ln = lane_id(); asm volatile("" : "+v"(ln));
+            const int hw = wid < 4 ? wid - 1 : wid - 2;
             unsigned k = 0;
             for (int m = hw; m < NC; m += NHELP, ++k) rw_helper_chunk(lds, sq, m, k, hw, ln);
         } else {
-            int ln = lane; asm volatile("" : "+v"(ln));
+            int ln = lane_id(); asm volatile("" : "+v"(ln));
             for (int m = 0; m < NC; ++m) {
                 const int hw = m % NHELP; const unsigned k = (unsigned)(m / NHELP);
                 flag_wait(FLG + 8 + hw, k + 1);
@@ -1014,13 +1045,14 @@
     if ((++_sp & 255u) == 0u) { if (xb_ld(&(bar)[XB_TMO])) break; if (_sp > XB_SPIN_CAP) { atomicAdd(&(bar)[XB_TMO], 1u); break; } } } } while (0)
 
 struct XcdBarrier {
+    int wid;
     unsigned* bar; unsigned x;
     volatile LAS unsigned* st;
 };
 
-__device__ __forceinline__ XcdBarrier xcd_barrier_post(unsigned* bar, volatile LAS unsigned* st) {
-    XcdBarrier b; b.bar = bar; b.x = xb_xcc_id(); b.st = st;
-    if (threadIdx.x == 0) (void)xb_add(&bar[XB_XCNT(b.x)], 1u);
+__device__ __forceinline__ XcdBarrier xcd_barrier_post(unsigned* bar, volatile LAS unsigned* st, int kwid) {
+    XcdBarrier b; b.wid = kwid; b.bar = bar; b.x = xb_xcc_id(); b.st = st;
+    if (kwid == 0 && lane_id() == 0) (void)xb_add(&bar[XB_XCNT(b.x)], 1u);
     return b;
 }
 __device__ __forceinline__ void xcd_barrier_complete(unsigned* bar, unsigned x, unsigned& nloc, unsigned& nx) {
@@ -1040,7 +1072,7 @@
 __device__ __forceinline__ void xcd_barrier(const XcdBarrier& b) {
     asm volatile("s_waitcnt vmcnt(0)" ::: "memory");
     __syncthreads();
-    if (threadIdx.x == 0) {
+    if (b.wid == 0 && lane_id() == 0) {
         unsigned* bar = b.bar;
         __builtin_amdgcn_s_waitcnt(0);
         unsigned nloc = b.st[0], nx = b.st[1];
@@ -1066,6 +1098,36 @@
     __syncthreads();
 }
 
+DI void finish_out(const Params& p, int G, int kwid) {
+    const int lane = lane_id(), gw = blockIdx.x * 8 + kwid, NGW = G * 8;
+    const GAS float* slab = (const GAS float*)(p.ws + WS_SLAB); const GAS float* xs = (const GAS float*)p.in[1];
+    GAS float* out = (GAS float*)p.out; GAS bf16_t* X1B = (GAS bf16_t*)(p.ws + WS_X1B); GAS float* SSQ = (GAS float*)(p.ws + WS_SSQ);
+    for (int r = gw; r < MS; r += NGW) {
+        float ss = 0.f;
+#pragma unroll
+        for (int j = 0; j < 4; ++j) {
+            const size_t o = (size_t)r * 1024 + 4 * lane + 256 * j;
+            f32x4 v = *(const GAS f32x4*)(xs + o);
+#pragma unroll
+            for (int sp = 0; sp < SPLIT_OUT; ++sp) v += *(const GAS f32x4*)(slab + (size_t)sp * MS * 1024 + o);
+            *(GAS f32x4*)(out + (size_t)MP * 1024 + o) = v;
+            u32x2 w; w.x = pk2(v[0], v[1]); w.y = pk2(v[2], v[3]); *(GAS u32x2*)(X1B + (size_t)MP * 1024 + o) = w;
+            ss += (v[0] * v[0] + v[1] * v[1]) + (v[2] * v[2] + v[3] * v[3]);
+        }
+        ss = wave_sum(ss);
+        if (lane < 16) SSQ[(size_t)(MP + r) * 16 + lane] = lane == 0 ? ss : 0.f;
+    }
+}
+DI void finish_down(const Params& p, int G, int kwid) {
+    const GAS float* slab = (const GAS float*)(p.ws + WS_SLAB); GAS float* out = (GAS float*)p.out + (size_t)MP * 1024;
+    for (int i = blockIdx.x * 512 + kwid * 64 + lane_id(); i < MS * 256; i += G * 512) {
+        f32x4 v = *(const GAS f32x4*)(out + (size_t)i * 4);
+#pragma unroll
+        for (int sp = 0; sp < SPLIT_DN; ++sp) v += *(const GAS f32x4*)(slab + (size_t)sp * MS * 1024 + (size_t)i * 4);
+        *(GAS f32x4*)(out + (size_t)i * 4) = v;
+    }
+}
+
 __global__ void __launch_bounds__(512, 2) fwd_kernel(Params p) {
     extern __shared__ __attribute__((aligned(16))) unsigned char lds_raw[];
     LAS unsigned char* lds = (LAS unsigned char*)lds_raw;
@@ -1073,37 +1135,42 @@
     unsigned char* ws = p.ws;
     const int lo = p.ph_lo, hi = p.ph_hi;
 #define IN(k) (lo <= (k) && (k) < hi)
+    const int kwid = __builtin_amdgcn_readfirstlane((int)(threadIdx.x >> 6));
     volatile LAS unsigned* bst = (volatile LAS unsigned*)(lds + LDS_BYTES - 16);
     if (threadIdx.x < 4) bst[threadIdx.x] = 0u;
     __syncthreads();
-    const XcdBarrier bar = xcd_barrier_post((unsigned*)(ws + WS_CTL), bst);
+    const XcdBarrier bar = xcd_barrier_post((unsigned*)(ws + WS_CTL), bst, kwid);
 #define SEAM(k) do { if (IN(k) && IN((k) + 1)) { xcd_barrier(bar); } } while (0)
-    if (IN(0)) { phase0(p, lds, G); }
+    if (IN(0)) { phase0(p, lds, G, kwid); }
     SEAM(0);
     if (IN(1)) {
-        pg8::Gemm g{(const bf16_t*)(ws + WS_H), (const bf16_t*)(ws + WS_WIN), MT, IN_PAD, 1024}; pg8::StaticOrder S; S.init(MT, IN_PAD, G, (int)blockIdx.x);
+        pg8::Gemm g{(const bf16_t*)(ws + WS_H), (const bf16_t*)(ws + WS_WIN), MT, IN_PAD, 1024}; pg8::StaticOrder S; S.init(MT, IN_PAD, 1024, G, (int)blockIdx.x);
         EpiIn E{(GAS bf16_t*)(ws + WS_Q), (GAS bf16_t*)(ws + WS_K), (GAS bf16_t*)(ws + WS_V), (GAS bf16_t*)(ws + WS_PRW), (GAS float*)p.out, (const GAS float*)(ws + WS_ROPE), (const GAS float*)p.in[8], (const GAS float*)p.in[9]};
-        pg8::gemm_phase<EpiIn, pg8::StaticOrder>(lds, g, S, E);
+        pg8::gemm_phase<EpiIn, pg8::StaticOrder>(lds, g, S, E, kwid);
     }
     SEAM(1);
-    if (IN(2)) { attn_phase(p, lds, G); rwkv_phase(p, lds, G); }
+    if (IN(2)) { attn_phase(p, lds, G, kwid); rwkv_phase(p, lds, G, kwid); }
     SEAM(2);
     if (IN(3)) {
-        pg8::Gemm g{(const bf16_t*)(ws + WS_MIX), (const bf16_t*)(ws + WS_WOUT), MT, 1024, 1024}; pg8::StaticOrder S; S.init(MT, 1024, G, (int)blockIdx.x);
-        EpiOut E{(const GAS float*)p.in[0], (const GAS float*)p.in[1], (GAS float*)p.out, (GAS bf16_t*)(ws + WS_X1B), (GAS float*)(ws + WS_SSQ)};
-        pg8::gemm_phase<EpiOut, pg8::StaticOrder>(lds, g, S, E);
+        pg8::Gemm g{(const bf16_t*)(ws + WS_MIX), (const bf16_t*)(ws + WS_WOUT), MT, 1024, 1024}; pg8::StaticOrder S; S.init(MT, 1024, 1024, G, (int)blockIdx.x, MP, SPLIT_OUT);
+        EpiOut E{(const GAS float*)p.in[0], (const GAS float*)p.in[1], (GAS float*)p.out, (GAS bf16_t*)(ws + WS_X1B), (GAS float*)(ws + WS_SSQ), (GAS float*)(ws + WS_SLAB)};
+        pg8::gemm_phase<EpiOut, pg8::StaticOrder>(lds, g, S, E, kwid);
+        xcd_barrier(bar);
+        finish_out(p, G, kwid);
     }
     SEAM(3);
     if (IN(4)) {
-        pg8::Gemm g{(const bf16_t*)(ws + WS_X1B), (const bf16_t*)(ws + WS_WUP), MT, D_FF, 1024}; pg8::StaticOrder S; S.init(MT, D_FF, G, (int)blockIdx.x);
+        pg8::Gemm g{(const bf16_t*)(ws + WS_X1B), (const bf16_t*)(ws + WS_WUP), MT, D_FF, 1024}; pg8::StaticOrder S; S.init(MT, D_FF, 1024, G, (int)blockIdx.x);
         EpiUp E{(const GAS float*)(ws + WS_SSQ), (GAS bf16_t*)(ws + WS_U)};
-        pg8::gemm_phase<EpiUp, pg8::StaticOrder>(lds, g, S, E);
+        pg8::gemm_phase<EpiUp, pg8::StaticOrder>(lds, g, S, E, kwid);
     }
     SEAM(4);
     if (IN(5)) {
-        pg8::Gemm g{(const bf16_t*)(ws + WS_U), (const bf16_t*)(ws + WS_WDN), MT, 1024, D_FF}; pg8::StaticOrder S; S.init(MT, 1024, G, (int)blockIdx.x);
-        EpiDown E{(GAS float*)p.out};
-        pg8::gemm_phase<EpiDown, pg8::StaticOrder>(lds, g, S, E);
+        pg8::Gemm g{(const bf16_t*)(ws + WS_U), (const bf16_t*)(ws + WS_WDN), MT, 1024, D_FF}; pg8::StaticOrder S; S.init(MT, 1024, D_FF, G, (int)blockIdx.x, MP, SPLIT_DN);
+        EpiDown E{(GAS float*)p.out, (GAS float*)(ws + WS_SLAB)};
+        pg8::gemm_phase<EpiDown, pg8::StaticOrder>(lds, g, S, E, kwid);
+        xcd_barrier(bar);
+        finish_down(p, G, kwid);
     }
 #undef IN
 #undef SEAM
```

New measurement: 2.120 ms. -5.3%, faster.
